# Performance work log

Measured on AMD Instinct MI355X. Metric: run time of the kernel, lower is better.

Reference implementation:

```python
"""Bidirectional hybrid encoder layer: sandwich-normalised parallel-branch token mixing.

One residual layer (DEPTH=1):
  h   = RMSNorm_pre(x)
  P   = h @ W_in                      (single combined input projection, columns partitioned)
  A   = bidirectional gated DeltaNet (8 heads, centred short conv on q/k/v, per-head decay,
        chunked WY delta rule, one scan per direction with its own decay/beta, directions summed)
        -> per-head RMSNorm * SiLU(z_A) -> W_proj_A (1024 -> D_MODEL)
  B   = bidirectional GLA (4 heads, low-rank data-dependent per-key-channel decay, chunked,
        one scan per direction with its own low-rank gate, directions summed)
        -> per-head RMSNorm * SiLU(g_B) -> W_proj_B (1024 -> D_MODEL)
  m   = sigmoid(gate_A) * A + sigmoid(gate_B) * B      (per-channel input-computed gates)
  out = x + RMSNorm_post(m @ W_out)

Inputs : x (BATCH, SEQ, D_MODEL) float32, plus per-layer parameters stacked on a leading DEPTH axis.
Output : (BATCH, SEQ, D_MODEL).
"""
import math
import jax, jax.numpy as jnp
from jax import lax
import numpy as np

D_MODEL = 1024
BATCH = 8
SEQ = 2048
DEPTH = 1

GDN_HEADS = 8
GDN_HEAD_DIM = 128
GDN_WIDTH = GDN_HEADS * GDN_HEAD_DIM
CONV_K = 5
GLA_HEADS = 4
GLA_KEY_DIM = D_MODEL // 2
GLA_VAL_DIM = D_MODEL
GLA_HEAD_V = GLA_VAL_DIM // GLA_HEADS
GLA_GATE_RANK = 16
GLA_GATE_NORMALIZER = 16.0
CHUNK = 64
NORM_EPS = 1e-6

IN_SIZES = [
    3 * GDN_WIDTH,
    GDN_WIDTH,
    GDN_HEADS,
    GDN_HEADS,
    GDN_HEADS,
    GDN_HEADS,
    GLA_KEY_DIM,
    GLA_KEY_DIM,
    GLA_VAL_DIM,
    GLA_VAL_DIM,
    GLA_GATE_RANK,
    GLA_GATE_RANK,
    D_MODEL,
    D_MODEL,
]
N_IN = int(sum(IN_SIZES))
IN_SPLITS = [int(s) for s in np.cumsum(IN_SIZES)[:-1]]


def rmsnorm(x, w):
    xf = x.astype(jnp.float32)
    y = xf * lax.rsqrt(jnp.mean(xf * xf, axis=-1, keepdims=True) + NORM_EPS)
    return (y * w.astype(jnp.float32)).astype(x.dtype)


def l2norm(x):
    return x * lax.rsqrt(jnp.sum(x * x, axis=-1, keepdims=True) + NORM_EPS)


def to_heads(x, n_heads):
    b, t, _ = x.shape
    return x.reshape(b, t, n_heads, -1).transpose(0, 2, 1, 3)


def from_heads(x):
    return x.transpose(0, 2, 1, 3)


def to_chunks(x):
    b, h, t = x.shape[:3]
    return x.reshape(b, h, t // CHUNK, CHUNK, *x.shape[3:])


def centred_depthwise_conv(x, w):
    c = x.shape[-1]
    return lax.conv_general_dilated(
        x, w[:, None, :].astype(x.dtype), window_strides=(1,),
        padding=[(CONV_K // 2, CONV_K // 2)],
        dimension_numbers=("NWC", "WIO", "NWC"), feature_group_count=c)


def gated_delta_rule(q, k, v, g, beta):
    """Chunked gated delta rule over one direction.
    S_t = a_t S_{t-1} (I - b_t k_t k_t^T) + b_t v_t k_t^T,  o_t = S_t q_t.
    q,k (B,H,T,Dk) l2-normalised; v (B,H,T,Dv); g = log a_t (B,H,T); beta (B,H,T)."""
    bsz, nh, t, dk = q.shape
    dv = v.shape[-1]
    q = to_chunks(q * (dk ** -0.5))
    k = to_chunks(k)
    v = to_chunks(v)
    beta = to_chunks(beta)
    g = jnp.cumsum(to_chunks(g), axis=-1)
    incl = jnp.tril(jnp.ones((CHUNK, CHUNK), dtype=bool))
    strict = jnp.tril(jnp.ones((CHUNK, CHUNK), dtype=bool), -1)
    diff = g[..., :, None] - g[..., None, :]
    decay = jnp.where(incl, jnp.exp(jnp.where(incl, diff, 0.0)), 0.0)
    kb = k * beta[..., None]
    lower = jnp.where(strict, jnp.einsum("bhnid,bhnjd->bhnij", kb, k) * decay, 0.0)
    rhs = jnp.concatenate([v * beta[..., None], kb * jnp.exp(g)[..., None]], axis=-1)
    sol = lax.linalg.triangular_solve(lower, rhs, left_side=True, lower=True,
                                      unit_diagonal=True)
    u, w = sol[..., :dv], sol[..., dv:]
    attn = jnp.einsum("bhnid,bhnjd->bhnij", q, k) * decay
    q_dec = q * jnp.exp(g)[..., None]
    g_last = g[..., -1]
    k_dec = k * jnp.exp(g_last[..., None] - g)[..., None]

    def step(S, inp):
        u_n, w_n, attn_n, qd_n, kd_n, gl_n = inp
        v_new = u_n - jnp.einsum("bhcd,bhde->bhce", w_n, S)
        o = (jnp.einsum("bhcd,bhde->bhce", qd_n, S)
             + jnp.einsum("bhij,bhje->bhie", attn_n, v_new))
        S = S * jnp.exp(gl_n)[..., None, None] + jnp.einsum("bhcd,bhce->bhde", kd_n, v_new)
        return S, o

    xs = tuple(jnp.moveaxis(a, 2, 0) for a in (u, w, attn, q_dec, k_dec, g_last))
    S0 = jnp.zeros((bsz, nh, dk, dv), q.dtype)
    _, o = lax.scan(step, S0, xs)
    return jnp.moveaxis(o, 0, 2).reshape(bsz, nh, t, dv)


def gla_chunked(q, k, v, gk):
    """Chunked gated linear attention over one direction.
    S_t = diag(exp(gk_t)) S_{t-1} + k_t v_t^T,  o_t = S_t^T q_t.
    q,k,gk (B,H,T,Dk); v (B,H,T,Dv)."""
    bsz, nh, t, dk = q.shape
    dv = v.shape[-1]
    q = to_chunks(q * (dk ** -0.5))
    k = to_chunks(k)
    v = to_chunks(v)
    G = jnp.cumsum(to_chunks(gk), axis=3)
    qg = q * jnp.exp(G)
    kg = k * jnp.exp(-G)
    incl = jnp.tril(jnp.ones((CHUNK, CHUNK), dtype=bool))
    attn = jnp.where(incl, jnp.einsum("bhnid,bhnjd->bhnij", qg, kg), 0.0)
    intra = jnp.einsum("bhnij,bhnje->bhnie", attn, v)
    G_last = G[..., -1, :]
    k_dec = k * jnp.exp(G_last[..., None, :] - G)

    def step(S, inp):
        qg_n, kd_n, v_n, gl_n = inp
        o = jnp.einsum("bhcd,bhde->bhce", qg_n, S)
        S = S * jnp.exp(gl_n)[..., :, None] + jnp.einsum("bhcd,bhce->bhde", kd_n, v_n)
        return S, o

    xs = tuple(jnp.moveaxis(a, 2, 0) for a in (qg, k_dec, v, G_last))
    S0 = jnp.zeros((bsz, nh, dk, dv), q.dtype)
    _, inter = lax.scan(step, S0, xs)
    o = jnp.moveaxis(inter, 0, 2) + intra
    return o.reshape(bsz, nh, t, dv)


def flip_t(a):
    return jnp.flip(a, axis=2)


def hybrid_layer(x, ln_pre_w, w_in, conv_w, a_log_fwd, a_log_bwd, dt_bias_fwd, dt_bias_bwd,
                 gdn_norm_w, w_proj_gdn, gk_w2_fwd, gk_b2_fwd, gk_w2_bwd, gk_b2_bwd,
                 gla_norm_w, w_proj_gla, w_out, ln_post_w):
    f32 = jnp.float32
    h = rmsnorm(x, ln_pre_w)
    proj = h @ w_in
    (qkv_a, z_a, a_f, a_b, b_f, b_b, q_b, k_b, v_b, g_b,
     r_f, r_b, gate_a, gate_b) = jnp.split(proj, IN_SPLITS, axis=-1)

    qkv_a = jax.nn.silu(centred_depthwise_conv(qkv_a, conv_w)).astype(f32)
    q_a, k_a, v_a = jnp.split(qkv_a, 3, axis=-1)
    q_a = l2norm(to_heads(q_a, GDN_HEADS))
    k_a = l2norm(to_heads(k_a, GDN_HEADS))
    v_a = to_heads(v_a, GDN_HEADS)
    lg_f = (-jnp.exp(a_log_fwd.astype(f32)) * jax.nn.softplus(a_f.astype(f32) + dt_bias_fwd.astype(f32))).transpose(0, 2, 1)
    lg_b = (-jnp.exp(a_log_bwd.astype(f32)) * jax.nn.softplus(a_b.astype(f32) + dt_bias_bwd.astype(f32))).transpose(0, 2, 1)
    beta_f = jax.nn.sigmoid(b_f.astype(f32)).transpose(0, 2, 1)
    beta_b = jax.nn.sigmoid(b_b.astype(f32)).transpose(0, 2, 1)
    o_a = (gated_delta_rule(q_a, k_a, v_a, lg_f, beta_f)
           + flip_t(gated_delta_rule(flip_t(q_a), flip_t(k_a), flip_t(v_a),
                                     flip_t(lg_b), flip_t(beta_b))))
    o_a = rmsnorm(from_heads(o_a), gdn_norm_w)
    o_a = o_a * jax.nn.silu(z_a.astype(f32)).reshape(o_a.shape)
    y_a = o_a.reshape(x.shape[0], x.shape[1], GDN_WIDTH).astype(x.dtype) @ w_proj_gdn

    q_bh = to_heads(q_b.astype(f32), GLA_HEADS)
    k_bh = to_heads(k_b.astype(f32), GLA_HEADS)
    v_bh = to_heads(v_b.astype(f32), GLA_HEADS)
    gk_f = jax.nn.log_sigmoid((r_f @ gk_w2_fwd + gk_b2_fwd).astype(f32)) / GLA_GATE_NORMALIZER
    gk_b = jax.nn.log_sigmoid((r_b @ gk_w2_bwd + gk_b2_bwd).astype(f32)) / GLA_GATE_NORMALIZER
    gk_f = to_heads(gk_f, GLA_HEADS)
    gk_b = to_heads(gk_b, GLA_HEADS)
    o_b = (gla_chunked(q_bh, k_bh, v_bh, gk_f)
           + flip_t(gla_chunked(flip_t(q_bh), flip_t(k_bh), flip_t(v_bh), flip_t(gk_b))))
    o_b = rmsnorm(from_heads(o_b), gla_norm_w)
    o_b = o_b * jax.nn.silu(g_b.astype(f32)).reshape(o_b.shape)
    y_b = o_b.reshape(x.shape[0], x.shape[1], GLA_VAL_DIM).astype(x.dtype) @ w_proj_gla

    merged = jax.nn.sigmoid(gate_a) * y_a + jax.nn.sigmoid(gate_b) * y_b
    out = merged @ w_out
    return x + rmsnorm(out, ln_post_w)


def setup_inputs(seed: int = 0) -> dict:
    key = jax.random.key(seed)
    ks = jax.random.split(key, 20)
    L, D = DEPTH, D_MODEL

    def nrm(k, shape, scale):
        return jax.random.normal(k, shape, jnp.float32) * scale

    def dt_bias(k):
        u = jax.random.uniform(k, (L, GDN_HEADS), jnp.float32)
        dt = jnp.exp(u * (math.log(0.1) - math.log(0.001)) + math.log(0.001))
        return dt + jnp.log(-jnp.expm1(-dt))

    def a_log(k):
        return jnp.log(jax.random.uniform(k, (L, GDN_HEADS), jnp.float32, 1.0, 16.0))

    return {
        "x": nrm(ks[0], (BATCH, SEQ, D), 1.0),
        "ln_pre_w": 1.0 + nrm(ks[1], (L, D), 0.02),
        "w_in": nrm(ks[2], (L, D, N_IN), D ** -0.5),
        "conv_w": nrm(ks[3], (L, CONV_K, 3 * GDN_WIDTH), CONV_K ** -0.5),
        "a_log_fwd": a_log(ks[4]),
        "a_log_bwd": a_log(ks[5]),
        "dt_bias_fwd": dt_bias(ks[6]),
        "dt_bias_bwd": dt_bias(ks[7]),
        "gdn_norm_w": 1.0 + nrm(ks[8], (L, GDN_HEAD_DIM), 0.02),
        "w_proj_gdn": nrm(ks[9], (L, GDN_WIDTH, D), GDN_WIDTH ** -0.5),
        "gk_w2_fwd": nrm(ks[10], (L, GLA_GATE_RANK, GLA_KEY_DIM), GLA_GATE_RANK ** -0.5),
        "gk_b2_fwd": nrm(ks[11], (L, GLA_KEY_DIM), 0.01),
        "gk_w2_bwd": nrm(ks[12], (L, GLA_GATE_RANK, GLA_KEY_DIM), GLA_GATE_RANK ** -0.5),
        "gk_b2_bwd": nrm(ks[13], (L, GLA_KEY_DIM), 0.01),
        "gla_norm_w": 1.0 + nrm(ks[14], (L, GLA_HEAD_V), 0.02),
        "w_proj_gla": nrm(ks[15], (L, GLA_VAL_DIM, D), GLA_VAL_DIM ** -0.5),
        "w_out": nrm(ks[16], (L, D, D), D ** -0.5),
        "ln_post_w": 1.0 + nrm(ks[17], (L, D), 0.02),
    }


def reference(x, ln_pre_w, w_in, conv_w, a_log_fwd, a_log_bwd, dt_bias_fwd, dt_bias_bwd,
              gdn_norm_w, w_proj_gdn, gk_w2_fwd, gk_b2_fwd, gk_w2_bwd, gk_b2_bwd,
              gla_norm_w, w_proj_gla, w_out, ln_post_w):
    h = x
    for l in range(DEPTH):
        h = hybrid_layer(h, ln_pre_w[l], w_in[l], conv_w[l], a_log_fwd[l], a_log_bwd[l],
                         dt_bias_fwd[l], dt_bias_bwd[l], gdn_norm_w[l], w_proj_gdn[l],
                         gk_w2_fwd[l], gk_b2_fwd[l], gk_w2_bwd[l], gk_b2_bwd[l],
                         gla_norm_w[l], w_proj_gla[l], w_out[l], ln_post_w[l])
    return h
```

## Files before the change

### kernel.hip

```cpp
#include <hip/hip_runtime.h>
#include <cstdio>
#include <cstdint>

#define GAS __attribute__((address_space(1)))
#define LAS __attribute__((address_space(3)))
typedef unsigned short bf16;
typedef unsigned v4u __attribute__((ext_vector_type(4)));
typedef unsigned v2u __attribute__((ext_vector_type(2)));
typedef float f32x4 __attribute__((ext_vector_type(4)));
#define LDS_WAIT() asm volatile("s_waitcnt lgkmcnt(0)" ::: "memory")

constexpr int BATCH = 8, SEQ = 2048, D = 1024, M = BATCH * SEQ, NIN = 9280;
constexpr float EPS = 1e-6f;
constexpr size_t MiB = 1 << 20;
constexpr int SRC_QKVA = 0, SRC_ZA = 3072, SRC_AF = 4096, SRC_QB = 4128, SRC_KB = 4640, SRC_VB = 5152, SRC_GB = 6176, SRC_RF = 7200, SRC_GA = 7232, SRC_GBm = 8256;

__device__ __forceinline__ unsigned f2bf(float f) { unsigned u = __builtin_bit_cast(unsigned, f); return (u + 0x7fffu + ((u >> 16) & 1u)) >> 16; }
__device__ __forceinline__ unsigned pk2(float lo, float hi) { return f2bf(lo) | (f2bf(hi) << 16); }
__device__ __forceinline__ float bf2f(unsigned short b) { return __builtin_bit_cast(float, (unsigned)b << 16); }
__device__ __forceinline__ float bflo(unsigned w) { return __builtin_bit_cast(float, w << 16); }
__device__ __forceinline__ float bfhi(unsigned w) { return __builtin_bit_cast(float, w & 0xffff0000u); }
__device__ __forceinline__ float sigmoidf_(float x) { return 1.0f / (1.0f + __expf(-x)); }
__device__ __forceinline__ float siluf_(float x) { return x / (1.0f + __expf(-x)); }
__device__ __forceinline__ float wave_sum(float v) {
#pragma unroll
    for (int o = 1; o < 64; o <<= 1) v += __shfl_xor(v, o);
    return v;
}
namespace pg8 {
#define PG8_LAS __attribute__((address_space(3)))
typedef unsigned short bf16_t;
typedef short bf16x8 __attribute__((ext_vector_type(8)));
typedef float f32x4 __attribute__((ext_vector_type(4)));
typedef unsigned u32x4 __attribute__((ext_vector_type(4)));
constexpr int BM = 256, BK = 64, HALF = 128, HTB = HALF * BK * 2  , STAGE_BYTES = 8 * HTB, NXCD = 8, WGM = 8;

__host__ __device__ __forceinline__ int lds_byte(int r, int c) { const int st = (r >> 4) * 2 + (c >> 5), rr = r & 15, cc = c & 31, ob = rr * 64 + cc * 2; return st * 1024 + (ob ^ (((ob >> 9) & 1) << 5)); }
__host__ __device__ __forceinline__ void stage_rc(int b, int& R, int& C) { const int st = b / 1024, sb = b % 1024, swz = sb ^ (((sb >> 9) & 1) << 5); R = (st >> 1) * 16 + swz / 64; C = (st & 1) * 32 + (swz % 64) / 2; }
__host__ __device__ __forceinline__ int perm32(int rho) { const int n = rho >> 4, i = rho & 15; return 8 * (i >> 2) + 4 * n + (i & 3); }

struct Unit { int pm, pn; };
struct Gemm { const bf16_t* A; const bf16_t* Bt; int M, N, K, pad_;
    const bf16_t* A1 = nullptr; const bf16_t* A2 = nullptr; const bf16_t* A3 = nullptr; int t1 = 1 << 30, t2 = 1 << 30, t3 = 1 << 30;
    __host__ __device__ __forceinline__ const char* atile(int pm, size_t tstep) const {
        if (pm < t1) return (const char*)A + (size_t)pm * tstep;
        if (pm < t2) return (const char*)A1 + (size_t)(pm - t1) * tstep;
        if (pm < t3) return (const char*)A2 + (size_t)(pm - t2) * tstep;
        return (const char*)A3 + (size_t)(pm - t3) * tstep; }
};

struct StaticOrder {
    int nM, nN, nwg, G, c;
    __host__ __device__ void init(int M, int N, int G_, int c_) { nM = M / BM; nN = N / BM; nwg = nM * nN; G = G_; c = c_; }
    __host__ __device__ bool next(int i, Unit& u) const {
        const long L = (long)i * G + c; if (L >= nwg) return false;
        int wgid = (int)L; { const int q = nwg / NXCD, r = nwg % NXCD, xcd = wgid % NXCD, off = wgid / NXCD; wgid = (xcd < r ? xcd * (q + 1) : r * (q + 1) + (xcd - r) * q) + off; }
        const int nig = WGM * nN, gid = wgid / nig, fm = gid * WGM, gsz = (nM - fm) < WGM ? (nM - fm) : WGM;
        u.pm = fm + ((wgid % nig) % gsz); u.pn = (wgid % nig) / gsz; return true;
    }
    __device__ __forceinline__ void a_ready(const Unit&) const {}
    __device__ __forceinline__ void done(const Unit&) const {}
};

__device__ __forceinline__ unsigned cvt_pk_bf16(float lo, float hi) { unsigned r; asm volatile("v_cvt_pk_bf16_f32 %0, %1, %2" : "=v"(r) : "v"(lo), "v"(hi)); return r; }
struct EpiBf16 {
    static constexpr bool PERM = true, AFTER_DRAIN = false;
    bf16_t* O; int ldc; int split_cols; size_t split_stride;
    __device__ __forceinline__ void operator()(const f32x4 (&acc)[2][2][4][2], const Unit& u, int wr, int wc, int fr, int fq) const {
        const int row0 = u.pm * BM + wr * 64 + fr; int colt = u.pn * BM; bf16_t* base = O;
        if (split_cols) { const int t = colt / split_cols; base += (size_t)t * split_stride; colt -= t * split_cols; }
        const int col0 = colt + wc * 32 + 8 * fq;
#pragma unroll
        for (int ai = 0; ai < 2; ++ai)
#pragma unroll
            for (int m = 0; m < 4; ++m) { bf16_t* rowp = base + (size_t)(row0 + ai * HALF + m * 16) * ldc + col0;
#pragma unroll
                for (int bj = 0; bj < 2; ++bj) { const f32x4 v0 = acc[ai][bj][m][0], v1 = acc[ai][bj][m][1];
                    u32x4 w; w.x = cvt_pk_bf16(v0[0], v0[1]); w.y = cvt_pk_bf16(v0[2], v0[3]); w.z = cvt_pk_bf16(v1[0], v1[1]); w.w = cvt_pk_bf16(v1[2], v1[3]);
                    *(u32x4*)(rowp + bj * HALF) = w; } }
    }
};
template <int MODE> struct EpiGate {
    static constexpr bool PERM = true, AFTER_DRAIN = false;
    bf16_t* O; const bf16_t* G; const bf16_t* Add; int ldc, pad_;
    __device__ __forceinline__ void operator()(const f32x4 (&acc)[2][2][4][2], const Unit& u, int wr, int wc, int fr, int fq) const {
        const int row0 = u.pm * BM + wr * 64 + fr; const int col0 = u.pn * BM + wc * 32 + 8 * fq;
#pragma unroll
        for (int ai = 0; ai < 2; ++ai)
#pragma unroll
            for (int m = 0; m < 4; ++m) { const size_t ro = (size_t)(row0 + ai * HALF + m * 16) * ldc + col0;
#pragma unroll
                for (int bj = 0; bj < 2; ++bj) { const f32x4 v0 = acc[ai][bj][m][0], v1 = acc[ai][bj][m][1];
                    const u32x4 gw = *(const u32x4*)(G + ro + bj * HALF);
                    float r[8]; const float a[8] = {v0[0], v0[1], v0[2], v0[3], v1[0], v1[1], v1[2], v1[3]};
#pragma unroll
                    for (int i = 0; i < 4; ++i) { const unsigned w = gw[i]; const float g0 = __builtin_bit_cast(float, w << 16), g1 = __builtin_bit_cast(float, w & 0xffff0000u);
                        if (MODE == 0) { r[2 * i] = a[2 * i] * __builtin_amdgcn_rcpf(1.0f + __builtin_amdgcn_exp2f(-1.4426950408889634f * g0)); r[2 * i + 1] = a[2 * i + 1] * __builtin_amdgcn_rcpf(1.0f + __builtin_amdgcn_exp2f(-1.4426950408889634f * g1)); }
                        else { r[2 * i] = g0 * a[2 * i] * __builtin_amdgcn_rcpf(1.0f + __builtin_amdgcn_exp2f(-1.4426950408889634f * a[2 * i])); r[2 * i + 1] = g1 * a[2 * i + 1] * __builtin_amdgcn_rcpf(1.0f + __builtin_amdgcn_exp2f(-1.4426950408889634f * a[2 * i + 1])); } }
                    if (Add) { const u32x4 aw = *(const u32x4*)(Add + ro + bj * HALF);
#pragma unroll
                        for (int i = 0; i < 4; ++i) { const unsigned w = aw[i]; r[2 * i] += __builtin_bit_cast(float, w << 16); r[2 * i + 1] += __builtin_bit_cast(float, w & 0xffff0000u); } }
                    u32x4 w; w.x = cvt_pk_bf16(r[0], r[1]); w.y = cvt_pk_bf16(r[2], r[3]); w.z = cvt_pk_bf16(r[4], r[5]); w.w = cvt_pk_bf16(r[6], r[7]);
                    *(u32x4*)(O + ro + bj * HALF) = w; } }
    }
};
struct EpiF32 {
    static constexpr bool PERM = false, AFTER_DRAIN = false;
    float* O; int ldc, pad_;
    __device__ __forceinline__ void operator()(const f32x4 (&acc)[2][2][4][2], const Unit& u, int wr, int wc, int fr, int fq) const {
        const int row0 = u.pm * BM + wr * 64 + fr; const int col0 = u.pn * BM + wc * 32 + 4 * fq;
#pragma unroll
        for (int ai = 0; ai < 2; ++ai)
#pragma unroll
            for (int m = 0; m < 4; ++m) { float* rowp = O + (size_t)(row0 + ai * HALF + m * 16) * ldc + col0;
#pragma unroll
                for (int bj = 0; bj < 2; ++bj)
#pragma unroll
                    for (int n = 0; n < 2; ++n) *(f32x4*)(rowp + bj * HALF + n * 16) = acc[ai][bj][m][n]; }
    }
};
struct EpiP1b {
    static constexpr bool PERM = true, AFTER_DRAIN = false;
    const bf16_t* ob; bf16_t* gates; size_t gate_stride; bf16_t* ob_out;
    __device__ __forceinline__ void operator()(const f32x4 (&acc)[2][2][4][2], const Unit& u, int wr, int wc, int fr, int fq) const {
        if (u.pn < 4) { EpiGate<1> E{ob_out, ob, nullptr, 1024, 0}; E(acc, u, wr, wc, fr, fq); }
        else { Unit v = u; v.pn = (u.pn - 4) & 3; EpiBf16 E{gates + (size_t)((u.pn - 4) >> 2) * gate_stride, 1024, 0, 0}; E(acc, v, wr, wc, fr, fq); }
    }
};
struct EpiRmsRes {
    static constexpr bool PERM = false, AFTER_DRAIN = true;
    const float* xres; const float* w; float* out; float* xbuf; unsigned* cnt;
    __device__ __forceinline__ void fused(f32x4 (&acc)[2][2][4][2], const Unit& u, int wr, int wc, int fr, int fq, PG8_LAS unsigned char* lds, int wid, int lane) const {
        PG8_LAS float* P = (PG8_LAS float*)lds;
        PG8_LAS float* R = (PG8_LAS float*)(lds + 4096);
#pragma unroll
        for (int ai = 0; ai < 2; ++ai)
#pragma unroll
            for (int m = 0; m < 4; ++m) { float s = 0.f;
#pragma unroll
                for (int bj = 0; bj < 2; ++bj)
#pragma unroll
                    for (int n = 0; n < 2; ++n) { const f32x4 x = acc[ai][bj][m][n]; s += (x[0] * x[0] + x[1] * x[1]) + (x[2] * x[2] + x[3] * x[3]); }
                s += __shfl_xor(s, 16); s += __shfl_xor(s, 32);
                if (fq == 0) P[(ai * HALF + wr * 64 + m * 16 + fr) * 4 + wc] = s; }
        asm volatile("s_waitcnt lgkmcnt(0)" ::: "memory"); __builtin_amdgcn_s_barrier(); asm volatile("" ::: "memory");
        const int row = wid * 32 + (lane & 31);
        if (lane < 32) { const f32x4 p = *(const PG8_LAS f32x4*)(P + row * 4);
            __hip_atomic_store(xbuf + (size_t)(u.pm * BM + row) * 4 + u.pn, (p[0] + p[1]) + (p[2] + p[3]), __ATOMIC_RELAXED, __HIP_MEMORY_SCOPE_AGENT); }
        asm volatile("s_waitcnt vmcnt(0)" ::: "memory");
        if (lane == 0) __hip_atomic_fetch_add(cnt + 64 * u.pm, 1u, __ATOMIC_RELAXED, __HIP_MEMORY_SCOPE_AGENT);
        if (wid == 0) {
            for (unsigned sp = 0; (unsigned)__builtin_amdgcn_readfirstlane((int)__hip_atomic_load(cnt + 64 * u.pm, __ATOMIC_RELAXED, __HIP_MEMORY_SCOPE_AGENT)) < 32u && sp < (1u << 22); ++sp) __builtin_amdgcn_s_sleep(2);
        }
        asm volatile("s_waitcnt vmcnt(0) lgkmcnt(0)" ::: "memory"); __builtin_amdgcn_s_barrier(); asm volatile("" ::: "memory");
        if (lane < 32) { const float* sl = xbuf + (size_t)(u.pm * BM + row) * 4; float t = 0.f;
#pragma unroll
            for (int i = 0; i < 4; ++i) t += __hip_atomic_load(sl + i, __ATOMIC_RELAXED, __HIP_MEMORY_SCOPE_AGENT);
            R[row] = 1.0f / sqrtf(t * (1.0f / 1024.0f) + 1e-6f); }
        asm volatile("s_waitcnt vmcnt(0) lgkmcnt(0)" ::: "memory"); __builtin_amdgcn_s_barrier(); asm volatile("" ::: "memory");
        const int col0 = u.pn * BM + wc * 32 + 4 * fq;
#pragma unroll
        for (int ai = 0; ai < 2; ++ai)
#pragma unroll
            for (int m = 0; m < 4; ++m) { const int r = ai * HALF + wr * 64 + m * 16 + fr; const float rs = R[r]; const size_t off = (size_t)(u.pm * BM + r) * 1024 + col0;
#pragma unroll
                for (int bj = 0; bj < 2; ++bj)
#pragma unroll
                    for (int n = 0; n < 2; ++n) { const int c = bj * HALF + n * 16; const f32x4 xv = *(const f32x4*)(xres + off + c); const f32x4 wv = *(const f32x4*)(w + col0 + c);
                        *(f32x4*)(out + off + c) = xv + acc[ai][bj][m][n] * rs * wv; }
                if (m & 1) asm volatile("" ::: "memory"); }
    }
};
struct PairOrder {
    StaticOrder S; int nM, nN;
    __host__ __device__ void init(int M, int N, int G_, int c_) { S.init(M, N, G_, c_); nM = M / BM; nN = N / BM; }
    __host__ __device__ bool next(int i, Unit& u) const { if (i > 1) return false; Unit b; if (!S.next(0, b)) return false; u.pm = b.pm + i * nM; u.pn = b.pn + i * nN; return true; }
    __device__ __forceinline__ void a_ready(const Unit&) const {}
    __device__ __forceinline__ void done(const Unit&) const {}
};
struct EpiMerge {
    static constexpr bool PERM = true, AFTER_DRAIN = false;
    bf16_t* m1; bf16_t* merged; const bf16_t* gates; size_t gate_stride; int nM, nN;
    __device__ __forceinline__ void operator()(const f32x4 (&acc)[2][2][4][2], const Unit& u, int wr, int wc, int fr, int fq) const {
        if (u.pm < nM) { EpiGate<0> E{m1, gates, nullptr, 1024, 0}; E(acc, u, wr, wc, fr, fq); }
        else { Unit v; v.pm = u.pm - nM; v.pn = u.pn - nN; EpiGate<0> E{merged, gates + gate_stride, m1, 1024, 0}; E(acc, v, wr, wc, fr, fq); }
    }
};
template <class Epi, class Sched, bool ALIGN_EPI = false, bool SP2 = false>
__device__ __forceinline__ void gemm_phase(PG8_LAS unsigned char* lds, const Gemm g, const Sched& S, const Epi& E) {
    int tid_l = threadIdx.x; asm volatile("" : "+v"(tid_l));
    const int tid = tid_l, wid = __builtin_amdgcn_readfirstlane(tid >> 6), lane = tid & 63, wr = wid >> 2, wc = wid & 3, fr = lane & 15, fq = lane >> 4;
    const int K = g.K, nt = K / BK;
    unsigned voffA[2], voffB[2];
#pragma unroll
    for (int i = 0; i < 2; ++i) { int R, C; stage_rc(tid * 16 + i * 8192, R, C); const int Rb = Epi::PERM ? ((R & ~31) + perm32(R & 31)) : R;
        voffA[i] = (unsigned)(R * K + C) * 2u; voffB[i] = (unsigned)(Rb * K + C) * 2u; }
    const size_t kstep = (size_t)(BK * 2);
    const size_t hstep = (size_t)HALF * K * 2;
    const size_t tstep = 2 * hstep;
    const unsigned ldsw = (unsigned)wid * 1024u;
    const int aoff = lds_byte(wr * 64 + fr, fq * 8), boff = lds_byte(wc * 32 + fr, fq * 8);
#define PG8_SA(b, h) (((b) * 2 + (h)) * HTB)
#define PG8_SB(b, h) ((4 + (b) * 2 + (h)) * HTB)
#define PG8_STAGE(bufoff, gbase, voff) do { _Pragma("unroll") for (int _i = 0; _i < 2; ++_i) \
        __builtin_amdgcn_global_load_lds((const unsigned*)((const char*)(gbase) + (voff)[_i]), (PG8_LAS unsigned*)(lds + (bufoff) + ldsw + _i * 8192), 16, 0, 0); } while (0)
#define PG8_LDA(dst, b, h) do { _Pragma("unroll") for (int m = 0; m < 4; ++m) _Pragma("unroll") for (int k = 0; k < 2; ++k) dst[m][k] = *(const PG8_LAS bf16x8*)(lds + PG8_SA(b, h) + aoff + m * 2048 + k * 1024); } while (0)
#define PG8_LDB(dst, b, h) do { _Pragma("unroll") for (int n = 0; n < 2; ++n) _Pragma("unroll") for (int k = 0; k < 2; ++k) dst[n][k] = *(const PG8_LAS bf16x8*)(lds + PG8_SB(b, h) + boff + n * 2048 + k * 1024); } while (0)
#define PG8_MMA(ai, bj, At, Bt) do { __builtin_amdgcn_s_setprio(1); _Pragma("unroll") for (int m = 0; m < 4; ++m) _Pragma("unroll") for (int n = 0; n < 2; ++n) _Pragma("unroll") for (int k = 0; k < 2; ++k) \
        acc[ai][bj][m][n] = __builtin_amdgcn_mfma_f32_16x16x32_bf16(Bt[n][k], At[m][k], acc[ai][bj][m][n], 0, 0, 0); __builtin_amdgcn_s_setprio(0); } while (0)
#define PG8_WAIT_V(n) asm volatile("s_waitcnt vmcnt(" #n ")" ::: "memory")
#define PG8_WAIT_L(n) asm volatile("s_waitcnt lgkmcnt(" #n ")" ::: "memory")
#define PG8_BAR __builtin_amdgcn_s_barrier()
#define PG8_SCHED __builtin_amdgcn_sched_barrier(0)
    Unit cur, nxt; int ui = 0;
    if (!S.next(0, cur)) return;
    f32x4 acc[2][2][4][2];
#pragma unroll
    for (int a = 0; a < 2; ++a)
#pragma unroll
        for (int b = 0; b < 2; ++b)
#pragma unroll
            for (int m = 0; m < 4; ++m)
#pragma unroll
                for (int n = 0; n < 2; ++n) acc[a][b][m][n] = (f32x4){0.f, 0.f, 0.f, 0.f};
    bf16x8 At[4][2], B0[2][2], B1[2][2];
    const char* cA = g.atile(cur.pm, tstep); const char* cB = (const char*)g.Bt + (size_t)cur.pn * tstep;
    S.a_ready(cur);
    if constexpr (SP2) {
        PG8_STAGE(PG8_SB(0, 0), cB, voffB); PG8_STAGE(PG8_SB(0, 1), cB + hstep, voffB); PG8_STAGE(PG8_SA(0, 0), cA, voffA); PG8_STAGE(PG8_SA(0, 1), cA + hstep, voffA);
        if (wr == 1) PG8_BAR;
        PG8_WAIT_V(2); PG8_BAR;
        PG8_STAGE(PG8_SB(1, 0), cB + kstep, voffB); PG8_STAGE(PG8_SA(1, 0), cA + kstep, voffA); PG8_STAGE(PG8_SB(1, 1), cB + hstep + kstep, voffB);
        PG8_WAIT_V(6); PG8_BAR;
    } else {
        PG8_STAGE(PG8_SB(0, 0), cB, voffB); PG8_STAGE(PG8_SA(0, 0), cA, voffA); PG8_STAGE(PG8_SB(0, 1), cB + hstep, voffB); PG8_STAGE(PG8_SA(0, 1), cA + hstep, voffA);
        if (wr == 1) PG8_BAR;
        PG8_WAIT_V(4); PG8_BAR;
        PG8_STAGE(PG8_SB(1, 0), cB + kstep, voffB); PG8_STAGE(PG8_SA(1, 0), cA + kstep, voffA); PG8_STAGE(PG8_SB(1, 1), cB + hstep + kstep, voffB);
        PG8_WAIT_V(6); PG8_BAR;
    }
    for (;;) {
        const bool has_next = S.next(ui + 1, nxt);
        const char* nA = has_next ? g.atile(nxt.pm, tstep) : cA; const char* nB = has_next ? (const char*)g.Bt + (size_t)nxt.pn * tstep : cB;
        for (int t = 0; t < nt; t += 2) {
            const bool last = (t == nt - 2);
            const char* a1 = cA + (size_t)(t + 1) * kstep;
            const char* a2 = last ? nA : cA + (size_t)(t + 2) * kstep; const char* b2 = last ? nB : cB + (size_t)(t + 2) * kstep;
            const char* a3 = a2 + kstep; const char* b3 = b2 + kstep;
            if (last && has_next) S.a_ready(nxt);
            if constexpr (SP2) {
            PG8_LDB(B0, 0, 0); PG8_LDB(B1, 0, 1); PG8_SCHED; PG8_LDA(At, 0, 0); PG8_STAGE(PG8_SA(1, 1), a1 + hstep, voffA);
            PG8_WAIT_V(8); PG8_WAIT_L(0); PG8_BAR; PG8_MMA(0, 0, At, B0); PG8_MMA(0, 1, At, B1); PG8_BAR; PG8_SCHED;
            PG8_LDA(At, 0, 1); PG8_STAGE(PG8_SB(0, 0), b2, voffB); PG8_STAGE(PG8_SB(0, 1), b2 + hstep, voffB); PG8_STAGE(PG8_SA(0, 0), a2, voffA);
            PG8_WAIT_V(8); PG8_WAIT_L(0); PG8_BAR; PG8_MMA(1, 0, At, B0); PG8_MMA(1, 1, At, B1); PG8_BAR; PG8_SCHED;
            PG8_LDB(B0, 1, 0); PG8_LDB(B1, 1, 1); PG8_SCHED; PG8_LDA(At, 1, 0); PG8_STAGE(PG8_SA(0, 1), a2 + hstep, voffA);
            PG8_WAIT_V(8); PG8_WAIT_L(0); PG8_BAR; PG8_MMA(0, 0, At, B0); PG8_MMA(0, 1, At, B1); PG8_BAR; PG8_SCHED;
            PG8_LDA(At, 1, 1); PG8_STAGE(PG8_SB(1, 0), b3, voffB); PG8_STAGE(PG8_SB(1, 1), b3 + hstep, voffB); PG8_STAGE(PG8_SA(1, 0), a3, voffA);
            PG8_WAIT_V(8); PG8_WAIT_L(0); PG8_BAR; PG8_MMA(1, 0, At, B0); PG8_MMA(1, 1, At, B1); PG8_BAR; PG8_SCHED;
            } else {
            PG8_LDB(B0, 0, 0); PG8_SCHED; PG8_LDA(At, 0, 0); PG8_STAGE(PG8_SA(1, 1), a1 + hstep, voffA);
            PG8_WAIT_L(8); PG8_BAR; PG8_WAIT_L(0); PG8_MMA(0, 0, At, B0); PG8_BAR; PG8_SCHED;
            PG8_LDB(B1, 0, 1); PG8_STAGE(PG8_SB(0, 0), b2, voffB);
            PG8_BAR; PG8_WAIT_L(0); PG8_MMA(0, 1, At, B1); PG8_BAR;
            PG8_LDA(At, 0, 1); PG8_STAGE(PG8_SA(0, 0), a2, voffA);
            PG8_BAR; PG8_WAIT_L(0); PG8_MMA(1, 0, At, B0); PG8_BAR; PG8_SCHED;
            PG8_STAGE(PG8_SB(0, 1), b2 + hstep, voffB);
            PG8_WAIT_V(6); PG8_BAR; PG8_MMA(1, 1, At, B1); PG8_BAR;
            PG8_LDB(B0, 1, 0); PG8_SCHED; PG8_LDA(At, 1, 0); PG8_STAGE(PG8_SA(0, 1), a2 + hstep, voffA);
            PG8_WAIT_L(8); PG8_BAR; PG8_WAIT_L(0); PG8_MMA(0, 0, At, B0); PG8_BAR; PG8_SCHED;
            PG8_LDB(B1, 1, 1); PG8_STAGE(PG8_SB(1, 0), b3, voffB);
            PG8_BAR; PG8_WAIT_L(0); PG8_MMA(0, 1, At, B1); PG8_BAR;
            PG8_LDA(At, 1, 1); PG8_STAGE(PG8_SA(1, 0), a3, voffA);
            PG8_BAR; PG8_WAIT_L(0); PG8_MMA(1, 0, At, B0); PG8_BAR; PG8_SCHED;
            PG8_STAGE(PG8_SB(1, 1), b3 + hstep, voffB);
            PG8_WAIT_V(6); PG8_BAR; PG8_MMA(1, 1, At, B1); PG8_BAR;
            }
        }
        if constexpr (ALIGN_EPI) { if (wr == 0) PG8_BAR; }
        if constexpr (!Epi::AFTER_DRAIN) { E(acc, cur, wr, wc, fr, fq); S.done(cur); }
        if (!has_next) break;
#pragma unroll
        for (int a = 0; a < 2; ++a)
#pragma unroll
            for (int b = 0; b < 2; ++b)
#pragma unroll
                for (int m = 0; m < 4; ++m)
#pragma unroll
                    for (int n = 0; n < 2; ++n) acc[a][b][m][n] = (f32x4){0.f, 0.f, 0.f, 0.f};
        cur = nxt; cA = nA; cB = nB; ++ui;
        if constexpr (ALIGN_EPI) { if (wr == 1) PG8_BAR; }
    }
    PG8_WAIT_V(0);
    if constexpr (!ALIGN_EPI) { if (wr == 0) PG8_BAR; }
    PG8_BAR;
    if constexpr (Epi::AFTER_DRAIN) { E.fused(acc, cur, wr, wc, fr, fq, lds, wid, lane); S.done(cur); }
#undef PG8_SA
#undef PG8_SB
#undef PG8_STAGE
#undef PG8_LDA
#undef PG8_LDB
#undef PG8_MMA
#undef PG8_WAIT_V
#undef PG8_WAIT_L
#undef PG8_BAR
#undef PG8_SCHED
}
}
typedef __bf16 bf16x2_t __attribute__((ext_vector_type(2)));
typedef float f32x2_t __attribute__((ext_vector_type(2)));
typedef short bf16x8 __attribute__((ext_vector_type(8)));
typedef float f32x16 __attribute__((ext_vector_type(16)));
#define MFMA32(a, b, c) __builtin_amdgcn_mfma_f32_32x32x16_bf16((a), (b), (c), 0, 0, 0)
__device__ __forceinline__ unsigned pkbf(float a, float b) { bf16x2_t v = __builtin_convertvector((f32x2_t){a, b}, bf16x2_t); return __builtin_bit_cast(unsigned, v); }
__device__ __forceinline__ bf16x8 pack8(const f32x16& x, int s) { v4u p; p.x = pkbf(x[8 * s], x[8 * s + 1]); p.y = pkbf(x[8 * s + 2], x[8 * s + 3]); p.z = pkbf(x[8 * s + 4], x[8 * s + 5]); p.w = pkbf(x[8 * s + 6], x[8 * s + 7]); return __builtin_bit_cast(bf16x8, p); }
__device__ __forceinline__ f32x16 zero16() { f32x16 z;
#pragma unroll
    for (int i = 0; i < 16; ++i) z[i] = 0.f; return z; }
constexpr int CHUNK = 64, NCH = SEQ / CHUNK;
constexpr float QSCALE = 0.08838834764831845f;
__device__ __forceinline__ void glds_blocks(LAS unsigned char* dst, const unsigned char* src, int nblk, int wv, int nw, int lane) {
    for (int b = wv; b < nblk; b += nw)
        __builtin_amdgcn_global_load_lds((const unsigned*)(src + (size_t)b * 1024 + lane * 16), (LAS unsigned*)(dst + b * 1024), 16, 0, 0);
}
__device__ __forceinline__ void glds_blocks_asm(LAS unsigned char* dst, const unsigned char* src, int nblk, int wv, int nw, int lane) {
    for (int b = wv; b < nblk; b += nw) {
        const unsigned la = (unsigned)(size_t)(dst + b * 1024);
        asm volatile("s_mov_b32 m0, %1\n\ts_nop 0\n\tglobal_load_lds_dwordx4 %0, off" :: "v"(src + (size_t)b * 1024 + lane * 16), "s"(la) : "memory");
    }
}
__device__ __forceinline__ bf16x8 lds_frag(const LAS unsigned char* base, int blk, int lane) { return *(const LAS bf16x8*)(base + blk * 1024 + lane * 16); }

namespace gdn {
constexpr int B_KA = 0, B_QA = 16384, B_SC = 32768, B_KT = 34816, B_TBF = 51200, B_AF = 59392, B_TBB = 67584, B_AB = 75776, B_VT = 83968, BLOB = 100352;
constexpr int XBLK = 34, YBLK = 32;
}

__device__ __forceinline__ float row16_sum(float v) {
    v += __builtin_bit_cast(float, __builtin_amdgcn_mov_dpp(__builtin_bit_cast(int, v), 0xB1, 0xF, 0xF, true));
    v += __builtin_bit_cast(float, __builtin_amdgcn_mov_dpp(__builtin_bit_cast(int, v), 0x4E, 0xF, 0xF, true));
    v += __builtin_bit_cast(float, __builtin_amdgcn_mov_dpp(__builtin_bit_cast(int, v), 0x141, 0xF, 0xF, true));
    v += __builtin_bit_cast(float, __builtin_amdgcn_mov_dpp(__builtin_bit_cast(int, v), 0x140, 0xF, 0xF, true));
    return v;
}
__device__ __forceinline__ float quad_sum(float v) {
    v += __builtin_bit_cast(float, __builtin_amdgcn_mov_dpp(__builtin_bit_cast(int, v), 0xB1, 0xF, 0xF, true));
    v += __builtin_bit_cast(float, __builtin_amdgcn_mov_dpp(__builtin_bit_cast(int, v), 0x4E, 0xF, 0xF, true));
    return v;
}
struct GdnPrepArgs {
    const bf16 *pq, *pk, *pv;
    const float* small;
    const float* conv_w;
    const float *a_log_f, *a_log_b, *dtb_f, *dtb_b;
    unsigned char* blob;
    int nseq, pad_;
};
namespace gdn {
constexpr int L_PRE = 0, L_QN = 52224, L_KN = L_QN + 17408, L_SC = L_KN + 17408, L_LPF = L_SC + 1024, L_LPB = L_LPF + 16384, L_AF = L_LPB + 16384, L_AB = L_AF + 9216, L_TBF = L_AB + 9216, L_TBB = L_TBF + 9216, L_END = L_TBB + 9216;
static_assert(L_END <= 160 * 1024 - 256, "gdn prep LDS");
constexpr int QS_ = 272, AS_ = 144;

__device__ __forceinline__ v4u frag_rm_perm(const LAS unsigned char* img, int st, int rt, int ks, int lane) {
    const int r = lane & 31, hh = lane >> 5; const LAS unsigned char* p = img + (32 * rt + r) * st + (16 * ks + 4 * hh) * 2;
    const v2u lo = *(const LAS v2u*)p, hi = *(const LAS v2u*)(p + 16);
    return (v4u){lo.x, lo.y, hi.x, hi.y};
}
__device__ __forceinline__ v4u frag_tr_perm(const LAS unsigned char* img, int st, int rt, int ks, int lane) {
    const int r = lane & 31, hh = lane >> 5; const LAS unsigned char* p = img + (16 * ks + 4 * hh) * st + (32 * rt + r) * 2;
    unsigned short e[8];
#pragma unroll
    for (int j = 0; j < 8; ++j) e[j] = *(const LAS unsigned short*)(p + (8 * (j >> 2) + (j & 3)) * st);
    return (v4u){(unsigned)e[0] | ((unsigned)e[1] << 16), (unsigned)e[2] | ((unsigned)e[3] << 16), (unsigned)e[4] | ((unsigned)e[5] << 16), (unsigned)e[6] | ((unsigned)e[7] << 16)};
}
__device__ __forceinline__ v4u frag16_rm(const LAS unsigned char* img, int st, int rt, int ks, int lane) {
    const int r = lane & 15, q = lane >> 4; const LAS unsigned char* p = img + (16 * rt + r) * st + (32 * ks + 4 * q) * 2;
    const v2u lo = *(const LAS v2u*)p, hi = *(const LAS v2u*)(p + 32);
    return (v4u){lo.x, lo.y, hi.x, hi.y};
}
__device__ __forceinline__ v4u frag16_tr(const LAS unsigned char* img, int st, int rt, int ks, int lane) {
    const int r = lane & 15, q = lane >> 4; const LAS unsigned char* p = img + (32 * ks + 4 * q) * st + (16 * rt + r) * 2;
    unsigned short e[8];
#pragma unroll
    for (int j = 0; j < 8; ++j) e[j] = *(const LAS unsigned short*)(p + (16 * (j >> 2) + (j & 3)) * st);
    return (v4u){(unsigned)e[0] | ((unsigned)e[1] << 16), (unsigned)e[2] | ((unsigned)e[3] << 16), (unsigned)e[4] | ((unsigned)e[5] << 16), (unsigned)e[6] | ((unsigned)e[7] << 16)};
}
}

#define LBAR() do { asm volatile("s_waitcnt lgkmcnt(0)" ::: "memory"); __builtin_amdgcn_s_barrier(); asm volatile("" ::: "memory"); } while (0)
__device__ __forceinline__ void gdn_prep_issue(LAS unsigned char* lds, const GdnPrepArgs& A, int unit, int w, int lane, const unsigned char* zero_page) {
    using namespace gdn;
    const int n = unit % NCH, h = (unit / NCH) % 8, sq = unit / (NCH * 8); const size_t row0 = (size_t)sq * SEQ; const int t0 = n * CHUNK;
    for (int q4 = w; q4 < 51; q4 += 8) {
        const int seg = q4 * 4 + (lane >> 4), r = seg / 3, m = seg % 3, tl = t0 - 2 + r;
        const bf16* pmat = A.pq + (size_t)m * (size_t)(A.pk - A.pq);
        const unsigned char* src = (tl >= 0 && tl < SEQ) ? (const unsigned char*)(pmat + (row0 + tl) * 1024 + h * 128) : zero_page;
        __builtin_amdgcn_global_load_lds((const unsigned*)(src + (lane & 15) * 16), (LAS unsigned*)(lds + L_PRE + q4 * 1024), 16, 0, 0);
    }
}
__device__ __forceinline__ f32x4 gdn_prep_scal(const GdnPrepArgs& A, int unit, int lane) {
    const int n = unit % NCH, h = (unit / NCH) % 8, sq = unit / (NCH * 8);
    const float* sm = A.small + ((size_t)sq * SEQ + n * CHUNK + lane) * 64;
    return (f32x4){sm[h], sm[8 + h], sm[16 + h], sm[24 + h]};
}
__device__ __forceinline__ void gdn_prep_phase(LAS unsigned char* lds, const GdnPrepArgs& A, int bid, int G, const unsigned char* zero_page) {
    using namespace gdn;
    int tid_l = threadIdx.x; asm volatile("" : "+v"(tid_l));
    const int tid = tid_l, lane = tid & 63, w = __builtin_amdgcn_readfirstlane(tid >> 6);
    const int nunits = A.nseq * 8 * NCH; const int pflg = A.pad_;
    int unit = bid;
    f32x4 smn = (f32x4){0.f, 0.f, 0.f, 0.f};
    if (unit < nunits) { gdn_prep_issue(lds, A, unit, w, lane, zero_page); if (w == 0) smn = gdn_prep_scal(A, unit, lane); }
  for (; unit < nunits; unit += G) {
    const int h = (unit / NCH) % 8;
    unsigned char* blob = A.blob + (size_t)unit * BLOB;
    if (w == 0) {
        const float xf = smn.x + A.dtb_f[h], xb = smn.y + A.dtb_b[h];
        const float spf = xf > 20.f ? xf : 0.6931471805599453f * __builtin_amdgcn_logf(1.0f + __builtin_amdgcn_exp2f(1.4426950408889634f * xf));
        const float spb = xb > 20.f ? xb : 0.6931471805599453f * __builtin_amdgcn_logf(1.0f + __builtin_amdgcn_exp2f(1.4426950408889634f * xb));
        const float gf = -__expf(A.a_log_f[h]) * spf, gb = -__expf(A.a_log_b[h]) * spb;
        float pf = gf, pb = gb;
#define SCAN_STEP(ctrl, rmask) do { pf += __builtin_bit_cast(float, __builtin_amdgcn_update_dpp(0, __builtin_bit_cast(int, pf), ctrl, rmask, 0xf, false)); \
                                     pb += __builtin_bit_cast(float, __builtin_amdgcn_update_dpp(0, __builtin_bit_cast(int, pb), ctrl, rmask, 0xf, false)); } while (0)
        SCAN_STEP(0x111, 0xf); SCAN_STEP(0x112, 0xf); SCAN_STEP(0x114, 0xf); SCAN_STEP(0x118, 0xf); SCAN_STEP(0x142, 0xa); SCAN_STEP(0x143, 0xc);
#undef SCAN_STEP
        const float totb = __builtin_bit_cast(float, __builtin_amdgcn_readlane(__builtin_bit_cast(int, pb), 63));
        const float gcf = pf, gcb = totb - pb + gb;
        LAS float* sc = (LAS float*)(lds + L_SC);
        sc[lane] = gcf; sc[64 + lane] = gcb; sc[128 + lane] = sigmoidf_(smn.z); sc[192 + lane] = sigmoidf_(smn.w);
        float* gsc = (float*)(blob + B_SC); if (pflg & 8) gsc = (float*)(lds + L_LPF);
        const float glf = __builtin_bit_cast(float, __builtin_amdgcn_readlane(__builtin_bit_cast(int, pf), 63)), glb = totb;
        gsc[lane] = gcf; gsc[64 + lane] = gcb; gsc[128 + lane] = __expf(gcf); gsc[192 + lane] = __expf(gcb); gsc[256 + lane] = __expf(glf - gcf); gsc[320 + lane] = __expf(glb - gcb);
        if (lane < 2) gsc[384 + lane] = __expf(lane ? glb : glf);
    }
    __syncthreads();
    if (!(pflg & 32)) {
        const int p0 = 8 * w;
#pragma unroll
        for (int m = 0; m < 3; ++m) {
            float wc[5][2];
#pragma unroll
            for (int tau = 0; tau < 5; ++tau) { const f32x2_t t2 = *(const f32x2_t*)(A.conv_w + tau * 3072 + m * 1024 + h * 128 + 2 * lane); wc[tau][0] = t2.x; wc[tau][1] = t2.y; }
            float in[12][2];
#pragma unroll
            for (int i = 0; i < 12; ++i) { const unsigned u = *(const LAS unsigned*)(lds + L_PRE + ((p0 + i) * 3 + m) * 256 + lane * 4); in[i][0] = bflo(u); in[i][1] = bfhi(u); }
            float y[8][2];
#pragma unroll
            for (int pp = 0; pp < 8; ++pp)
#pragma unroll
                for (int c = 0; c < 2; ++c) { float s = 0.f;
#pragma unroll
                    for (int tau = 0; tau < 5; ++tau) s += wc[tau][c] * in[pp + tau][c];
                    y[pp][c] = s * __builtin_amdgcn_rcpf(1.0f + __builtin_amdgcn_exp2f(-1.4426950408889634f * s)); }
            if (m < 2) {
#pragma unroll
                for (int pp = 0; pp < 8; ++pp) { float ss = row16_sum(y[pp][0] * y[pp][0] + y[pp][1] * y[pp][1]); ss += __shfl_xor(ss, 16); ss += __shfl_xor(ss, 32); const float rn = __builtin_amdgcn_rsqf(ss + EPS);
                    *(LAS unsigned*)(lds + (m == 0 ? L_QN : L_KN) + (p0 + pp) * QS_ + lane * 4) = pkbf(y[pp][0] * rn, y[pp][1] * rn); }
            } else {
#pragma unroll
                for (int c = 0; c < 2; ++c) { v4u o; o.x = pkbf(y[0][c], y[1][c]); o.y = pkbf(y[2][c], y[3][c]); o.z = pkbf(y[4][c], y[5][c]); o.w = pkbf(y[6][c], y[7][c]);
                    if (!(pflg & 8)) *(v4u*)(blob + B_VT + (2 * lane + c) * 128 + p0 * 2) = o; }
            }
        }
    }
    __syncthreads();
    { const int un = unit + G; if (un < nunits) { gdn_prep_issue(lds, A, un, w, lane, zero_page); if (w == 0) smn = gdn_prep_scal(A, un, lane); } }
    {
        const int which = w >> 2, rt = (w >> 1) & 1, ct = w & 1, r = lane & 31, hh = lane >> 5;
        const LAS unsigned char* ia = lds + (which ? L_QN : L_KN) + (32 * rt + r) * QS_ + 16 * hh;
        const LAS unsigned char* ib = lds + L_KN + (32 * ct + r) * QS_ + 16 * hh;
        f32x16 acc = zero16();
#pragma unroll
        for (int ks = 0; ks < 8; ++ks) acc = MFMA32(*(const LAS bf16x8*)(ia + 32 * ks), *(const LAS bf16x8*)(ib + 32 * ks), acc);
        const LAS float* sc = (const LAS float*)(lds + L_SC);
        const int j = 32 * ct + r; const float gfj = sc[j], gbj = sc[64 + j];
#pragma unroll
        for (int reg = 0; reg < 16; ++reg) {
            const int i = 32 * rt + (reg & 3) + 8 * (reg >> 2) + 4 * hh; const float val = acc[reg];
            const float ef = __expf(sc[i] - gfj), eb = __expf(sc[64 + i] - gbj);
            if (which == 0) {
                const float lf = (i > j) ? sc[128 + i] * val * ef : 0.f, lb = (i < j) ? sc[192 + i] * val * eb : 0.f;
                ((LAS float*)(lds + L_LPF))[i * 64 + (j & 3) * 16 + (j >> 2)] = lf;
                const int i2 = 63 - i, j2 = 63 - j;
                ((LAS float*)(lds + L_LPB))[i2 * 64 + (j2 & 3) * 16 + (j2 >> 2)] = lb;
            } else {
                const float af = (i >= j) ? QSCALE * val * ef : 0.f, ab = (i <= j) ? QSCALE * val * eb : 0.f;
                *(LAS unsigned short*)(lds + L_AF + i * AS_ + j * 2) = (unsigned short)(pkbf(af, 0.f) & 0xffffu);
                *(LAS unsigned short*)(lds + L_AB + i * AS_ + j * 2) = (unsigned short)(pkbf(ab, 0.f) & 0xffffu);
            }
        }
    }
    LBAR();
    if (!(pflg & 16)) {
        const int dir = w >> 2, li = (w & 3) * 64 + lane, j = li >> 2, q = li & 3;
        const LAS float* LP = (const LAS float*)(lds + (dir ? L_LPB : L_LPF)) + q * 16;
        float t[16];
#pragma unroll
        for (int a = 0; a < 16; ++a) t[a] = 0.f;
        f32x4 lq[3][4];
#define SOLVE_LD(i_) do { _Pragma("unroll") for (int a4 = 0; a4 < ((i_) + 15) / 16; ++a4) lq[(i_) % 3][a4] = *(const LAS f32x4*)(LP + (i_) * 64 + 4 * a4); } while (0)
        SOLVE_LD(0); SOLVE_LD(1);
#pragma unroll
        for (int i = 0; i < 64; ++i) {
            if (i + 2 < 48) SOLVE_LD(i + 2);
            else if (i + 1 >= 48 && i + 1 < 64) SOLVE_LD(i + 1);
            float p0 = 0.f, p1 = 0.f;
#pragma unroll
            for (int a4 = 0; a4 < (i + 15) / 16; ++a4) { const f32x4 lv = lq[i % 3][a4];
                p0 = __builtin_fmaf(lv.x, t[4 * a4], p0); p1 = __builtin_fmaf(lv.y, t[4 * a4 + 1], p1); p0 = __builtin_fmaf(lv.z, t[4 * a4 + 2], p0); p1 = __builtin_fmaf(lv.w, t[4 * a4 + 3], p1); }
            float p = quad_sum(p0 + p1);
            const float ti = (i == j ? 1.f : 0.f) - p;
            if (q == (i & 3)) t[i >> 2] = ti;
            __builtin_amdgcn_sched_barrier(0);
        }
#undef SOLVE_LD
        const LAS float* sc = (const LAS float*)(lds + L_SC);
        if (dir == 0) { const float bj = sc[128 + j];
#pragma unroll
            for (int a = 0; a < 16; ++a) *(LAS unsigned short*)(lds + L_TBF + (4 * a + q) * AS_ + j * 2) = (unsigned short)(pkbf(t[a] * bj, 0.f) & 0xffffu);
        } else { const int jo = 63 - j; const float bj = sc[192 + jo];
#pragma unroll
            for (int a = 0; a < 16; ++a) *(LAS unsigned short*)(lds + L_TBB + (63 - (4 * a + q)) * AS_ + jo * 2) = (unsigned short)(pkbf(t[a] * bj, 0.f) & 0xffffu);
        }
    }
    LBAR();
    if (!(pflg & 64)) for (int blk = w; blk < 80; blk += 8) {
        v4u f; int off;
        if (blk < 16)      { f = frag16_rm(lds + L_KN, QS_, blk >> 2, blk & 3, lane); off = B_KA + blk * 1024; }
        else if (blk < 32) { const int b = blk - 16; f = frag16_rm(lds + L_QN, QS_, b >> 2, b & 3, lane); off = B_QA + b * 1024; }
        else if (blk < 48) { const int b = blk - 32; f = frag16_tr(lds + L_KN, QS_, b >> 1, b & 1, lane); off = B_KT + b * 1024; }
        else { const int b = blk - 48, wh = b >> 3, bb = b & 7; const int lo = wh == 0 ? L_TBF : wh == 1 ? L_AF : wh == 2 ? L_TBB : L_AB;
               f = frag16_rm(lds + lo, AS_, bb >> 1, bb & 1, lane); off = B_TBF + b * 1024; }
        if (!(pflg & 8)) *(v4u*)(blob + off + lane * 16) = f; else asm volatile("" :: "v"(f));
    }
    LBAR();
  }
}
struct GdnChainArgs {
    const unsigned char* blob;
    unsigned char* stg;
    unsigned* flag;
    int nseq, flags;
};
namespace gdn { constexpr int C_Y = XBLK * 1024, C_BUF = C_Y + YBLK * 1024, C_END = 2 * C_BUF; }
#define CHAIN_SPIN_CAP (1u << 22)
#define MFMA16(a, b, c) __builtin_amdgcn_mfma_f32_16x16x32_bf16((a), (b), (c), 0, 0, 0)
__device__ __forceinline__ bf16x8 pack16(const f32x4& a, const f32x4& b) { v4u p; p.x = pkbf(a.x, a.y); p.y = pkbf(a.z, a.w); p.z = pkbf(b.x, b.y); p.w = pkbf(b.z, b.w); return __builtin_bit_cast(bf16x8, p); }

__device__ __forceinline__ void gdn_chain_unit(LAS unsigned char* lds, const GdnChainArgs& A, int item) {
    using namespace gdn;
    int tid_l = threadIdx.x; asm volatile("" : "+v"(tid_l));
    const int tid = tid_l, lane = tid & 63, w = __builtin_amdgcn_readfirstlane(tid >> 6);
    const int r = lane & 15, q = lane >> 4;
    const int c = item & 1, h = (item >> 1) & 7, sq = item >> 4; const int flags = A.flags;
    const size_t unit0 = (size_t)(sq * 8 + h) * NCH;
    const f32x4 z4 = (f32x4){0.f, 0.f, 0.f, 0.f};
    f32x4 S[8];
#pragma unroll
    for (int t = 0; t < 8; ++t) S[t] = z4;
    v2u vnext[4];
    unsigned long long pwn[4]; bool have = false; unsigned fnext = 0u;
#define GDN_ISSUE(s_, buf_) do { const int n_ = c ? NCH - 1 - (s_) : (s_); const unsigned char* bl_ = A.blob + (unit0 + n_) * BLOB; LAS unsigned char* d_ = lds + (buf_) * C_BUF; \
        { const unsigned char* vp_ = bl_ + B_VT + (16 * w + r) * 128 + 8 * q; _Pragma("unroll") for (int i = 0; i < 4; ++i) vnext[i] = *(const v2u*)(vp_ + 32 * i); } \
        if (!(flags & 4)) { glds_blocks_asm(d_, bl_, XBLK, w, 8, lane); \
            if (c == 0) glds_blocks_asm(d_ + C_Y, bl_ + B_KT, YBLK, w, 8, lane); \
            else { glds_blocks_asm(d_ + C_Y, bl_ + B_KT, 16, w, 8, lane); glds_blocks_asm(d_ + C_Y + 16384, bl_ + B_TBB, 16, w, 8, lane); } } } while (0)
    GDN_ISSUE(0, 0);
    __builtin_amdgcn_s_waitcnt(0x0F70);
    __syncthreads();
    for (int s = 0; s < NCH; ++s) {
        const int n = c ? NCH - 1 - s : s;
        v2u vcur[4];
#pragma unroll
        for (int i = 0; i < 4; ++i) vcur[i] = vnext[i];
        unsigned long long* sp = (unsigned long long*)(A.stg + (unit0 + n) * 16384 + w * 2048) + lane;
        unsigned* fl = A.flag + (unit0 + n) * 8 + w;
        unsigned long long pw[4];
        if (s >= NCH / 2 && !(flags & 1)) {
            if (have) {
#pragma unroll
                for (int i = 0; i < 4; ++i) pw[i] = pwn[i];
            } else {
                for (unsigned sp_ = 0; __builtin_amdgcn_readfirstlane((int)__hip_atomic_load(fl, __ATOMIC_RELAXED, __HIP_MEMORY_SCOPE_AGENT)) == 0 && sp_ < CHAIN_SPIN_CAP; ++sp_) __builtin_amdgcn_s_sleep(2);
#pragma unroll
                for (int i = 0; i < 4; ++i) pw[i] = __hip_atomic_load(sp + i * 64, __ATOMIC_RELAXED, __HIP_MEMORY_SCOPE_AGENT);
                __builtin_amdgcn_s_waitcnt(0x0F70);
            }
        }
        have = false;
        if (s + 1 >= NCH / 2 && s + 1 < NCH && !(flags & 1) && __builtin_amdgcn_readfirstlane((int)fnext) != 0) {
            const int n1 = c ? NCH - 2 - s : s + 1; const unsigned long long* sp1 = (const unsigned long long*)(A.stg + (unit0 + n1) * 16384 + w * 2048) + lane;
#pragma unroll
            for (int i = 0; i < 4; ++i) pwn[i] = __hip_atomic_load(sp1 + i * 64, __ATOMIC_RELAXED, __HIP_MEMORY_SCOPE_AGENT);
            have = true;
        }
        if (s + 2 >= NCH / 2 && s + 2 < NCH && !(flags & 1)) { const int n2 = c ? NCH - 3 - s : s + 2; fnext = __hip_atomic_load(A.flag + (unit0 + n2) * 8 + w, __ATOMIC_RELAXED, __HIP_MEMORY_SCOPE_AGENT); }
        if (s + 1 < NCH) GDN_ISSUE(s + 1, (s + 1) & 1);
        const LAS unsigned char* X = lds + (s & 1) * C_BUF; const LAS unsigned char* Y = X + C_Y; const LAS unsigned char* YT = Y + 16384;
        const LAS float* sc = (const LAS float*)(X + B_SC);
        bf16x8 sb[4];
#pragma unroll
        for (int k = 0; k < 4; ++k) sb[k] = pack16(S[2 * k], S[2 * k + 1]);
        f32x4 KS[4], QS[4];
#pragma unroll
        for (int rt = 0; rt < 4; ++rt) { KS[rt] = z4; QS[rt] = z4; }
        {
            constexpr int R = 8; bf16x8 ring[R];
#define G1_LD(i_) lds_frag(X + (((i_) & 1) ? B_QA : B_KA), ((i_) >> 3) * 4 + (((i_) >> 1) & 3), lane)
#pragma unroll
            for (int i = 0; i < R; ++i) ring[i] = G1_LD(i);
#pragma unroll
            for (int i = 0; i < 32; ++i) { const int rt = i >> 3, ks = (i >> 1) & 3;
                if (i & 1) QS[rt] = MFMA16(ring[i % R], sb[ks], QS[rt]); else KS[rt] = MFMA16(ring[i % R], sb[ks], KS[rt]);
                if (i + R < 32) ring[i % R] = G1_LD(i + R);
                __builtin_amdgcn_sched_barrier(0); }
#undef G1_LD
        }
#pragma unroll
        for (int rt = 0; rt < 4; ++rt) { const v2u vv = vcur[rt]; const f32x4 ev = *(const LAS f32x4*)(sc + 128 + c * 64 + 16 * rt + 4 * q);
            KS[rt].x = bflo(vv.x) - ev.x * KS[rt].x; KS[rt].y = bfhi(vv.x) - ev.y * KS[rt].y; KS[rt].z = bflo(vv.y) - ev.z * KS[rt].z; KS[rt].w = bfhi(vv.y) - ev.w * KS[rt].w; }
        bf16x8 rb[2] = {pack16(KS[0], KS[1]), pack16(KS[2], KS[3])};
        f32x4 vn[4];
#pragma unroll
        for (int rt = 0; rt < 4; ++rt) vn[rt] = z4;
        {   constexpr int R = 8; bf16x8 ring[R];
#pragma unroll
            for (int i = 0; i < R; ++i) ring[i] = lds_frag(YT, i, lane);
#pragma unroll
            for (int i = 0; i < 8; ++i) { vn[i >> 1] = MFMA16(ring[i], rb[i & 1], vn[i >> 1]); __builtin_amdgcn_sched_barrier(0); }
        }
        bf16x8 vb[2] = {pack16(vn[0], vn[1]), pack16(vn[2], vn[3])};
        f32x4 (&o)[4] = QS;
#pragma unroll
        for (int rt = 0; rt < 4; ++rt) { const f32x4 ev = *(const LAS f32x4*)(sc + 128 + c * 64 + 16 * rt + 4 * q);
            o[rt].x *= QSCALE * ev.x; o[rt].y *= QSCALE * ev.y; o[rt].z *= QSCALE * ev.z; o[rt].w *= QSCALE * ev.w; }
        {   constexpr int R = 8; bf16x8 ring[R];
#pragma unroll
            for (int i = 0; i < R; ++i) ring[i] = lds_frag(YT + 8192, i, lane);
#pragma unroll
            for (int i = 0; i < 8; ++i) { o[i >> 1] = MFMA16(ring[i], vb[i & 1], o[i >> 1]); __builtin_amdgcn_sched_barrier(0); }
        }
        if (!(flags & 1)) {
            if (s < NCH / 2) {
#pragma unroll
                for (int rt = 0; rt < 4; ++rt) __hip_atomic_store(sp + rt * 64, (unsigned long long)pkbf(o[rt].x, o[rt].y) | ((unsigned long long)pkbf(o[rt].z, o[rt].w) << 32), __ATOMIC_RELAXED, __HIP_MEMORY_SCOPE_AGENT);
            } else {
#pragma unroll
                for (int rt = 0; rt < 4; ++rt) { const unsigned plo = (unsigned)pw[rt], phi = (unsigned)(pw[rt] >> 32);
                    __hip_atomic_store(sp + rt * 64, (unsigned long long)pkbf(o[rt].x + bflo(plo), o[rt].y + bfhi(plo)) | ((unsigned long long)pkbf(o[rt].z + bflo(phi), o[rt].w + bfhi(phi)) << 32), __ATOMIC_RELAXED, __HIP_MEMORY_SCOPE_AGENT); }
            }
        }
#pragma unroll
        for (int rt = 0; rt < 4; ++rt) { const f32x4 ev = *(const LAS f32x4*)(sc + 256 + c * 64 + 16 * rt + 4 * q);
            vn[rt].x *= ev.x; vn[rt].y *= ev.y; vn[rt].z *= ev.z; vn[rt].w *= ev.w; }
        vb[0] = pack16(vn[0], vn[1]); vb[1] = pack16(vn[2], vn[3]);
        const float egl = sc[384 + c];
#pragma unroll
        for (int t = 0; t < 8; ++t) { S[t].x *= egl; S[t].y *= egl; S[t].z *= egl; S[t].w *= egl; }
        {   constexpr int R = 8; bf16x8 ring[R];
#pragma unroll
            for (int i = 0; i < R; ++i) ring[i] = lds_frag(Y, i, lane);
#pragma unroll
            for (int i = 0; i < 16; ++i) { S[i >> 1] = MFMA16(ring[i % R], vb[i & 1], S[i >> 1]); if (i + R < 16) ring[i % R] = lds_frag(Y, i + R, lane); __builtin_amdgcn_sched_barrier(0); }
        }
        __builtin_amdgcn_s_waitcnt(0x0F70);
        if (!(flags & 1) && lane == 0) __hip_atomic_store(fl, s < NCH / 2 ? 1u : 2u, __ATOMIC_RELAXED, __HIP_MEMORY_SCOPE_AGENT);
        __syncthreads();
    }
#undef GDN_ISSUE
}
namespace gla {
constexpr int B_QGF = 0, B_QGB = 16384, B_SC = 32768, B_KDTF = 33792, B_KDTB = 50176, BLOBA = 66560;
constexpr int B_VB = 0, B_INTRA = 32768, BLOBB = 65536;
constexpr int L_R = 0, L_QGF = 8192, L_KGF = L_QGF + 17408, L_KDF = L_KGF + 17408, L_QGB = L_KDF + 17408, L_KGB = L_QGB + 17408, L_KDB = L_KGB + 17408, L_V = L_KDB + 17408, L_TOT = L_V + 33792, L_AS = L_TOT + 4096, L_END = L_AS + 9216;
static_assert(L_END <= 160 * 1024 - 256, "gla prep LDS");
constexpr int QS_ = 272, VS_ = 528, AS_ = 144;
constexpr int C_X = 0, C_Y = 17408, C_CHAIN = 66560, C_EG = 2 * C_CHAIN, C_END = C_EG + 1024;
__device__ __forceinline__ v4u frag_tr_nat(const LAS unsigned char* img, int st, int colbase, int ks, int lane) {
    const int r = lane & 31, hh = lane >> 5; const LAS unsigned char* p = img + (16 * ks + 8 * hh) * st + (colbase + r) * 2;
    unsigned short e[8];
#pragma unroll
    for (int j = 0; j < 8; ++j) e[j] = *(const LAS unsigned short*)(p + j * st);
    return (v4u){(unsigned)e[0] | ((unsigned)e[1] << 16), (unsigned)e[2] | ((unsigned)e[3] << 16), (unsigned)e[4] | ((unsigned)e[5] << 16), (unsigned)e[6] | ((unsigned)e[7] << 16)};
}
__device__ __forceinline__ float logsig2(float x) { const float xc = fminf(fmaxf(x, -60.f), 60.f); return -__builtin_amdgcn_logf(1.0f + __builtin_amdgcn_exp2f(-1.4426950408889634f * xc)); }
}

struct GlaPrepArgs {
    const bf16* qk;
    const bf16* vb;
    const float* small;
    const float *w2f, *b2f, *w2b, *b2b;
    unsigned char* blobA;
    unsigned char* blobB;
    int nseq, pad_;
};

__device__ __forceinline__ void gla_prep_phase(LAS unsigned char* lds, const GlaPrepArgs& A, int bid, int G) {
    using namespace gla;
    int tid_l = threadIdx.x; asm volatile("" : "+v"(tid_l));
    const int tid = tid_l, lane = tid & 63, w = __builtin_amdgcn_readfirstlane(tid >> 6);
    const int nunits = A.nseq * 4 * NCH;
    f32x4 pr; v4u pv[4], pq[2], pk[2];
#define GLA_PREFETCH(u_) do { const int n_ = (u_) % NCH, h_ = ((u_) / NCH) % 4, sq_ = (u_) / (NCH * 4); const size_t r_ = (size_t)sq_ * SEQ + n_ * CHUNK; \
        pr = *(const f32x4*)(A.small + (r_ + (tid >> 3)) * 64 + 32 + (tid & 7) * 4); \
        _Pragma("unroll") for (int i = 0; i < 4; ++i) { const int id = i * 512 + tid; pv[i] = *(const v4u*)(A.vb + (r_ + (id >> 5)) * 1024 + h_ * 256 + (id & 31) * 8); } \
        _Pragma("unroll") for (int i = 0; i < 2; ++i) { const int id = i * 512 + tid; const bf16* qp_ = A.qk + (r_ + (id >> 4)) * 1024 + h_ * 128 + (id & 15) * 8; pq[i] = *(const v4u*)qp_; pk[i] = *(const v4u*)(qp_ + 512); } } while (0)
    int unit = bid;
    if (unit < nunits) GLA_PREFETCH(unit);
  for (; unit < nunits; unit += G) {
    const int h = (unit / NCH) % 4;
    unsigned char* blob = A.blobA + (size_t)unit * BLOBA; unsigned char* blobB = A.blobB + (size_t)unit * BLOBB;
    *(LAS f32x4*)(lds + L_R + (tid >> 3) * 128 + (tid & 7) * 16) = pr;
#pragma unroll
    for (int i = 0; i < 4; ++i) { const int id = i * 512 + tid; *(LAS v4u*)(lds + L_V + (id >> 5) * VS_ + (id & 31) * 16) = pv[i]; }
#pragma unroll
    for (int i = 0; i < 2; ++i) { const int id = i * 512 + tid; *(LAS v4u*)(lds + L_QGF + (id >> 4) * QS_ + (id & 15) * 16) = pq[i]; *(LAS v4u*)(lds + L_KGF + (id >> 4) * QS_ + (id & 15) * 16) = pk[i]; }
    LBAR();
    {
        const int dd = tid & 127, pg = tid >> 7, d = h * 128 + dd;
        float wf[16], wb[16];
#pragma unroll
        for (int i = 0; i < 16; ++i) { wf[i] = A.w2f[i * 512 + d]; wb[i] = A.w2b[i * 512 + d]; }
        const float bf_ = A.b2f[d], bb_ = A.b2b[d];
        float lf[16], lb[16];
#pragma unroll
        for (int pp = 0; pp < 16; ++pp) {
            const LAS float* rr = (const LAS float*)(lds + L_R) + (pg * 16 + pp) * 32;
            float xf = bf_, xb = bb_;
#pragma unroll
            for (int i4 = 0; i4 < 4; ++i4) { const f32x4 a = *(const LAS f32x4*)(rr + 4 * i4), b = *(const LAS f32x4*)(rr + 16 + 4 * i4);
                xf += a.x * wf[4 * i4] + a.y * wf[4 * i4 + 1] + a.z * wf[4 * i4 + 2] + a.w * wf[4 * i4 + 3];
                xb += b.x * wb[4 * i4] + b.y * wb[4 * i4 + 1] + b.z * wb[4 * i4 + 2] + b.w * wb[4 * i4 + 3]; }
            lf[pp] = logsig2(xf) * (1.f / 16.f); lb[pp] = logsig2(xb) * (1.f / 16.f);
        }
#pragma unroll
        for (int pp = 1; pp < 16; ++pp) lf[pp] += lf[pp - 1];
#pragma unroll
        for (int pp = 14; pp >= 0; --pp) lb[pp] += lb[pp + 1];
        LAS float* tot = (LAS float*)(lds + L_TOT);
        tot[pg * 128 + dd] = lf[15]; tot[512 + pg * 128 + dd] = lb[0];
        LBAR();
        float offf = 0.f, offb = 0.f, glf = 0.f, glb = 0.f;
#pragma unroll
        for (int g = 0; g < 4; ++g) { const float tf = tot[g * 128 + dd], tb = tot[512 + g * 128 + dd]; glf += tf; glb += tb; if (g < pg) offf += tf; if (g > pg) offb += tb; }
        const float eglf = __builtin_amdgcn_exp2f(glf), eglb = __builtin_amdgcn_exp2f(glb);
        if (pg == 0) { float* sc = (float*)(blob + B_SC); sc[dd] = eglf; sc[128 + dd] = eglb; }
#pragma unroll
        for (int pp = 0; pp < 16; ++pp) {
            const int o = (pg * 16 + pp) * QS_ + dd * 2;
            const float qv = bf2f(*(const LAS unsigned short*)(lds + L_QGF + o)) * QSCALE, kv = bf2f(*(const LAS unsigned short*)(lds + L_KGF + o));
            const float ef = __builtin_amdgcn_exp2f(lf[pp] + offf), eb = __builtin_amdgcn_exp2f(lb[pp] + offb);
            const float rf = __builtin_amdgcn_rcpf(ef), rb = __builtin_amdgcn_rcpf(eb);
            *(LAS unsigned short*)(lds + L_QGF + o) = (unsigned short)(pkbf(qv * ef, 0.f) & 0xffffu);
            *(LAS unsigned short*)(lds + L_KGF + o) = (unsigned short)(pkbf(kv * rf, 0.f) & 0xffffu);
            *(LAS unsigned short*)(lds + L_KDF + o) = (unsigned short)(pkbf(kv * rf * eglf, 0.f) & 0xffffu);
            *(LAS unsigned short*)(lds + L_QGB + o) = (unsigned short)(pkbf(qv * eb, 0.f) & 0xffffu);
            *(LAS unsigned short*)(lds + L_KGB + o) = (unsigned short)(pkbf(kv * rb, 0.f) & 0xffffu);
            *(LAS unsigned short*)(lds + L_KDB + o) = (unsigned short)(pkbf(kv * rb * eglb, 0.f) & 0xffffu);
        }
    }
    LBAR();
    { const int un = unit + G; if (un < nunits) GLA_PREFETCH(un); }
    if (w < 4) {
        const int rt = w >> 1, ct = w & 1, r = lane & 31, hh = lane >> 5;
        f32x16 af = zero16(), ab = zero16();
        if (rt >= ct) { const LAS unsigned char* ia = lds + L_QGF + (32 * rt + r) * QS_ + 16 * hh; const LAS unsigned char* ib = lds + L_KGF + (32 * ct + r) * QS_ + 16 * hh;
#pragma unroll
            for (int ks = 0; ks < 8; ++ks) af = MFMA32(*(const LAS bf16x8*)(ia + 32 * ks), *(const LAS bf16x8*)(ib + 32 * ks), af); }
        if (rt <= ct) { const LAS unsigned char* ia = lds + L_QGB + (32 * rt + r) * QS_ + 16 * hh; const LAS unsigned char* ib = lds + L_KGB + (32 * ct + r) * QS_ + 16 * hh;
#pragma unroll
            for (int ks = 0; ks < 8; ++ks) ab = MFMA32(*(const LAS bf16x8*)(ia + 32 * ks), *(const LAS bf16x8*)(ib + 32 * ks), ab); }
        const int j = 32 * ct + r;
#pragma unroll
        for (int reg = 0; reg < 16; ++reg) { const int i = 32 * rt + (reg & 3) + 8 * (reg >> 2) + 4 * hh;
            const float val = (i >= j ? af[reg] : 0.f) + (i <= j ? ab[reg] : 0.f);
            *(LAS unsigned short*)(lds + L_AS + i * AS_ + j * 2) = (unsigned short)(pkbf(val, 0.f) & 0xffffu); }
    } else {
        for (int blk = w - 4; blk < 64; blk += 4) {
            const int wh = blk >> 4, b = blk & 15; v4u f; int off;
            if (wh == 0)      { f = gdn::frag_rm_perm(lds + L_QGF, QS_, b >> 3, b & 7, lane); off = B_QGF; }
            else if (wh == 1) { f = gdn::frag_rm_perm(lds + L_QGB, QS_, b >> 3, b & 7, lane); off = B_QGB; }
            else if (wh == 2) { f = frag_tr_nat(lds + L_KDF, QS_, 32 * (b >> 2), b & 3, lane); off = B_KDTF; }
            else              { f = frag_tr_nat(lds + L_KDB, QS_, 32 * (b >> 2), b & 3, lane); off = B_KDTB; }
            *(v4u*)(blob + off + b * 1024 + lane * 16) = f;
        }
    }
    LBAR();
    {
        const int ct = w, r = lane & 31, hh = lane >> 5;
        f32x16 o[2] = {zero16(), zero16()};
#pragma unroll
        for (int ks = 0; ks < 4; ++ks) {
            const v4u fb = frag_tr_nat(lds + L_V, VS_, 32 * ct, ks, lane);
            *(v4u*)(blobB + B_VB + (ct * 4 + ks) * 1024 + lane * 16) = fb;
            const bf16x8 bfr = __builtin_bit_cast(bf16x8, fb);
#pragma unroll
            for (int rt = 0; rt < 2; ++rt) o[rt] = MFMA32(*(const LAS bf16x8*)(lds + L_AS + (32 * rt + r) * AS_ + (16 * ks + 8 * hh) * 2), bfr, o[rt]);
        }
        unsigned long long* ip = (unsigned long long*)(blobB + B_INTRA) + (size_t)ct * 512 + lane;
#pragma unroll
        for (int rt = 0; rt < 2; ++rt)
#pragma unroll
            for (int g = 0; g < 4; ++g) ip[(rt * 4 + g) * 64] = (unsigned long long)pkbf(o[rt][4 * g], o[rt][4 * g + 1]) | ((unsigned long long)pkbf(o[rt][4 * g + 2], o[rt][4 * g + 3]) << 32);
    }
    LBAR();
  }
#undef GLA_PREFETCH
}

struct GlaChainArgs {
    const unsigned char* blobA;
    const unsigned char* blobB;
    unsigned char* stg;
    unsigned* flag;
    int nseq, flags;
};
namespace gla { constexpr int CB_Y = 17408, CB_BUF = 66560, CB_END = 2 * CB_BUF; }
__device__ __forceinline__ void gla_chain_unit(LAS unsigned char* lds, const GlaChainArgs& A, int item) {
    using namespace gla;
    int tid_l = threadIdx.x; asm volatile("" : "+v"(tid_l));
    const int tid = tid_l, lane = tid & 63, w = __builtin_amdgcn_readfirstlane(tid >> 6);
    const int hh = lane >> 5;
    const int c = item & 1, h = (item >> 1) & 3, sq = item >> 3; const int flags = A.flags;
    const size_t unit0 = (size_t)(sq * 4 + h) * NCH;
    f32x16 S[4];
#pragma unroll
    for (int t = 0; t < 4; ++t) S[t] = zero16();
    unsigned long long pwn[8]; bool have = false; unsigned fnext = 0u;
#define GLA_ISSUE(s_, buf_) do { if (!(flags & 4)) { const int n_ = c ? NCH - 1 - (s_) : (s_); const unsigned char* bl_ = A.blobA + (unit0 + n_) * BLOBA; const unsigned char* bb_ = A.blobB + (unit0 + n_) * BLOBB; \
        LAS unsigned char* d_ = lds + (buf_) * CB_BUF; glds_blocks_asm(d_, bl_ + (c ? B_QGB : B_QGF), 16, w, 8, lane); if (w == 7) glds_blocks_asm(d_ + 16384, bl_ + B_SC, 1, 0, 1, lane); \
        glds_blocks_asm(d_ + CB_Y, bl_ + (c ? B_KDTB : B_KDTF), 16, w, 8, lane); glds_blocks_asm(d_ + CB_Y + 16384, bb_ + B_VB, 32, w, 8, lane); } } while (0)
    GLA_ISSUE(0, 0);
    __builtin_amdgcn_s_waitcnt(0x0F70);
    __syncthreads();
    for (int s = 0; s < NCH; ++s) {
        const int n = c ? NCH - 1 - s : s;
        unsigned long long* sp = (unsigned long long*)(A.stg + (unit0 + n) * 32768) + (size_t)w * 512 + lane;
        unsigned* fl = A.flag + (unit0 + n) * 8 + w;
        unsigned long long pw[8];
        if (s >= NCH / 2 && !(flags & 1)) {
            if (have) {
#pragma unroll
                for (int i = 0; i < 8; ++i) pw[i] = pwn[i];
            } else {
                for (unsigned sp_ = 0; __builtin_amdgcn_readfirstlane((int)__hip_atomic_load(fl, __ATOMIC_RELAXED, __HIP_MEMORY_SCOPE_AGENT)) == 0 && sp_ < CHAIN_SPIN_CAP; ++sp_) __builtin_amdgcn_s_sleep(2);
#pragma unroll
                for (int i = 0; i < 8; ++i) pw[i] = __hip_atomic_load(sp + i * 64, __ATOMIC_RELAXED, __HIP_MEMORY_SCOPE_AGENT);
                __builtin_amdgcn_s_waitcnt(0x0F70);
            }
        }
        have = false;
        if (s + 1 >= NCH / 2 && s + 1 < NCH && !(flags & 1) && __builtin_amdgcn_readfirstlane((int)fnext) != 0) {
            const int n1 = c ? NCH - 2 - s : s + 1; const unsigned long long* sp1 = (const unsigned long long*)(A.stg + (unit0 + n1) * 32768) + (size_t)w * 512 + lane;
#pragma unroll
            for (int i = 0; i < 8; ++i) pwn[i] = __hip_atomic_load(sp1 + i * 64, __ATOMIC_RELAXED, __HIP_MEMORY_SCOPE_AGENT);
            have = true;
        }
        if (s + 2 >= NCH / 2 && s + 2 < NCH && !(flags & 1)) { const int n2 = c ? NCH - 3 - s : s + 2; fnext = __hip_atomic_load(A.flag + (unit0 + n2) * 8 + w, __ATOMIC_RELAXED, __HIP_MEMORY_SCOPE_AGENT); }
        if (s + 1 < NCH) GLA_ISSUE(s + 1, (s + 1) & 1);
        const LAS unsigned char* X = lds + (s & 1) * CB_BUF; const LAS unsigned char* Y = X + CB_Y;
        const LAS float* EG = (const LAS float*)(X + 16384) + c * 128;
        bf16x8 sb[8];
#pragma unroll
        for (int t = 0; t < 4; ++t) { sb[2 * t] = pack8(S[t], 0); sb[2 * t + 1] = pack8(S[t], 1); }
        f32x16 o[2] = {zero16(), zero16()};
        {   constexpr int R = 6; bf16x8 ring[R];
#pragma unroll
            for (int i = 0; i < R; ++i) ring[i] = lds_frag(X, i, lane);
#pragma unroll
            for (int i = 0; i < 16; ++i) { o[i >> 3] = MFMA32(ring[i % R], sb[i & 7], o[i >> 3]); if (i + R < 16) ring[i % R] = lds_frag(X, i + R, lane); __builtin_amdgcn_sched_barrier(0); }
        }
        if (!(flags & 1)) {
            if (s < NCH / 2) {
#pragma unroll
                for (int rt = 0; rt < 2; ++rt)
#pragma unroll
                    for (int g = 0; g < 4; ++g) __hip_atomic_store(sp + (rt * 4 + g) * 64, (unsigned long long)pkbf(o[rt][4 * g], o[rt][4 * g + 1]) | ((unsigned long long)pkbf(o[rt][4 * g + 2], o[rt][4 * g + 3]) << 32), __ATOMIC_RELAXED, __HIP_MEMORY_SCOPE_AGENT);
            } else {
#pragma unroll
                for (int rt = 0; rt < 2; ++rt)
#pragma unroll
                    for (int g = 0; g < 4; ++g) { const unsigned plo = (unsigned)pw[rt * 4 + g], phi = (unsigned)(pw[rt * 4 + g] >> 32);
                        __hip_atomic_store(sp + (rt * 4 + g) * 64, (unsigned long long)pkbf(o[rt][4 * g] + bflo(plo), o[rt][4 * g + 1] + bfhi(plo)) | ((unsigned long long)pkbf(o[rt][4 * g + 2] + bflo(phi), o[rt][4 * g + 3] + bfhi(phi)) << 32), __ATOMIC_RELAXED, __HIP_MEMORY_SCOPE_AGENT); }
            }
        }
        {
            bf16x8 bfr[4];
#pragma unroll
            for (int ks = 0; ks < 4; ++ks) bfr[ks] = lds_frag(Y + 16384, w * 4 + ks, lane);
#pragma unroll
            for (int t = 0; t < 4; ++t)
#pragma unroll
                for (int g = 0; g < 4; ++g) { const f32x4 ev = *(const LAS f32x4*)(EG + 32 * t + 8 * g + 4 * hh);
                    S[t][4 * g] *= ev.x; S[t][4 * g + 1] *= ev.y; S[t][4 * g + 2] *= ev.z; S[t][4 * g + 3] *= ev.w; }
            constexpr int R = 5; bf16x8 ring[R];
#pragma unroll
            for (int i = 0; i < R; ++i) ring[i] = lds_frag(Y, i, lane);
#pragma unroll
            for (int i = 0; i < 16; ++i) { S[i >> 2] = MFMA32(ring[i % R], bfr[i & 3], S[i >> 2]); if (i + R < 16) ring[i % R] = lds_frag(Y, i + R, lane); __builtin_amdgcn_sched_barrier(0); }
        }
        __builtin_amdgcn_s_waitcnt(0x0F70);
        if (!(flags & 1) && lane == 0) __hip_atomic_store(fl, s < NCH / 2 ? 1u : 2u, __ATOMIC_RELAXED, __HIP_MEMORY_SCOPE_AGENT);
        __syncthreads();
    }
#undef GLA_ISSUE
}

template <int NC, bool S16>
__device__ __forceinline__ void p4_unit(LAS unsigned char* lds, const unsigned char* slot, const unsigned char* intra, const bf16* zg, const float* nw, bf16* out, const unsigned* done) {
    int tid_l = threadIdx.x; asm volatile("" : "+v"(tid_l));
    const int tid = tid_l, lane = tid & 63, w = __builtin_amdgcn_readfirstlane(tid >> 6), r = lane & 31, hh = lane >> 5;
    constexpr int ST = NC * 2 + 16, NB = (NC / 32) * 8, CPR = NC / 8;
    if (done) {
        for (unsigned sp_ = 0; sp_ < (1u << 22); ++sp_) { const unsigned f = lane < 8 ? __hip_atomic_load(done + lane, __ATOMIC_RELAXED, __HIP_MEMORY_SCOPE_AGENT) : 2u; if (__all(f == 2u)) break; __builtin_amdgcn_s_sleep(8); }
    }
    for (int b = w; b < NB; b += 8) {
        const unsigned long long v = __hip_atomic_load((const unsigned long long*)slot + b * 64 + lane, __ATOMIC_RELAXED, __HIP_MEMORY_SCOPE_AGENT);
        float x0 = bflo((unsigned)v), x1 = bfhi((unsigned)v), x2 = bflo((unsigned)(v >> 32)), x3 = bfhi((unsigned)(v >> 32));
        if (intra) { const unsigned long long iv = ((const unsigned long long*)intra)[b * 64 + lane];
            x0 += bflo((unsigned)iv); x1 += bfhi((unsigned)iv); x2 += bflo((unsigned)(iv >> 32)); x3 += bfhi((unsigned)(iv >> 32)); }
        int row, col;
        if (S16) { row = 16 * (b & 3) + 4 * (lane >> 4); col = 16 * (b >> 2) + (lane & 15); }
        else { row = 32 * ((b >> 2) & 1) + 8 * (b & 3) + 4 * hh; col = 32 * (b >> 3) + r; }
        LAS unsigned char* p = lds + row * ST + col * 2;
        const unsigned a = pkbf(x0, x1), bq = pkbf(x2, x3);
        *(LAS unsigned short*)p = (unsigned short)(a & 0xffffu); *(LAS unsigned short*)(p + ST) = (unsigned short)(a >> 16);
        *(LAS unsigned short*)(p + 2 * ST) = (unsigned short)(bq & 0xffffu); *(LAS unsigned short*)(p + 3 * ST) = (unsigned short)(bq >> 16);
    }
    __syncthreads();
#pragma unroll
    for (int it = 0; it < (64 * CPR) / 512; ++it) {
        const int idx = it * 512 + tid, row = idx / CPR, ch = idx % CPR;
        const v4u xw = *(const LAS v4u*)(lds + row * ST + ch * 16);
        float x[8] = {bflo(xw.x), bfhi(xw.x), bflo(xw.y), bfhi(xw.y), bflo(xw.z), bfhi(xw.z), bflo(xw.w), bfhi(xw.w)};
        float ss = 0.f;
#pragma unroll
        for (int i = 0; i < 8; ++i) ss += x[i] * x[i];
        ss = row16_sum(ss);
        if (NC == 256) ss += __shfl_xor(ss, 16);
        const float rstd = 1.0f / sqrtf(ss * (1.0f / NC) + EPS);
        f32x4 w0 = *(const f32x4*)(nw + ch * 8), w1 = *(const f32x4*)(nw + ch * 8 + 4);
        if (zg) { const v4u zw = *(const v4u*)(zg + (size_t)row * 1024 + ch * 8);
            const float z[8] = {bflo(zw.x), bfhi(zw.x), bflo(zw.y), bfhi(zw.y), bflo(zw.z), bfhi(zw.z), bflo(zw.w), bfhi(zw.w)};
            w0.x *= z[0] * __builtin_amdgcn_rcpf(1.0f + __expf(-z[0])); w0.y *= z[1] * __builtin_amdgcn_rcpf(1.0f + __expf(-z[1])); w0.z *= z[2] * __builtin_amdgcn_rcpf(1.0f + __expf(-z[2])); w0.w *= z[3] * __builtin_amdgcn_rcpf(1.0f + __expf(-z[3]));
            w1.x *= z[4] * __builtin_amdgcn_rcpf(1.0f + __expf(-z[4])); w1.y *= z[5] * __builtin_amdgcn_rcpf(1.0f + __expf(-z[5])); w1.z *= z[6] * __builtin_amdgcn_rcpf(1.0f + __expf(-z[6])); w1.w *= z[7] * __builtin_amdgcn_rcpf(1.0f + __expf(-z[7])); }
        v4u o; o.x = pkbf(x[0] * rstd * w0.x, x[1] * rstd * w0.y); o.y = pkbf(x[2] * rstd * w0.z, x[3] * rstd * w0.w); o.z = pkbf(x[4] * rstd * w1.x, x[5] * rstd * w1.y); o.w = pkbf(x[6] * rstd * w1.z, x[7] * rstd * w1.w);
        *(v4u*)(out + (size_t)row * 1024 + ch * 8) = o;
    }
    __syncthreads();
}
#define XB_TMO      128
#define XB_XCNT(j)  (256  + 64 * (j))
#define XB_XSUB(j)  (1280 + 64 * (j))
#define XB_XGEN(j)  (2304 + 64 * (j))
#define XB_TOP      3328
#define XB_TOPGEN   3392
#define XCD_BAR_WORDS 3456
#define XB_SPIN_CAP (1u << 18)

__device__ __forceinline__ unsigned xb_ld(unsigned* p)              { return __hip_atomic_load(p, __ATOMIC_RELAXED, __HIP_MEMORY_SCOPE_AGENT); }
__device__ __forceinline__ unsigned xb_add(unsigned* p, unsigned v) { return __hip_atomic_fetch_add(p, v, __ATOMIC_RELAXED, __HIP_MEMORY_SCOPE_AGENT); }
__device__ __forceinline__ unsigned xb_xcc_id() { return (unsigned)__builtin_amdgcn_s_getreg((3 << 11) | 20) & 0xFu; }
#define XB_SPIN(cond, bar) do { unsigned _sp = 0; while (cond) { __builtin_amdgcn_s_sleep(1); \
    if ((++_sp & 255u) == 0u) { if (xb_ld(&(bar)[XB_TMO])) break; if (_sp > XB_SPIN_CAP) { atomicAdd(&(bar)[XB_TMO], 1u); break; } } } } while (0)

struct XcdBarrier {
    unsigned* bar; unsigned x;
    volatile LAS unsigned* st;
};

__device__ __forceinline__ XcdBarrier xcd_barrier_post(unsigned* bar, volatile LAS unsigned* st) {
    XcdBarrier b; b.bar = bar; b.x = xb_xcc_id(); b.st = st;
    if (threadIdx.x == 0) (void)xb_add(&bar[XB_XCNT(b.x)], 1u);
    return b;
}
__device__ __forceinline__ void xcd_barrier_complete(unsigned* bar, unsigned x, unsigned& nloc, unsigned& nx) {
    const unsigned G = gridDim.x * gridDim.y * gridDim.z;
    unsigned sum, cnt, mine, sp = 0u;
    for (;;) {
        sum = 0u; cnt = 0u; mine = 0u;
#pragma unroll
        for (unsigned j = 0; j < 16; ++j) { const unsigned c = xb_ld(&bar[XB_XCNT(j)]); sum += c; cnt += (c > 0u) ? 1u : 0u; mine = (j == x) ? c : mine; }
        if (sum == G) break;
        __builtin_amdgcn_s_sleep(1);
        if ((++sp & 255u) == 0u) { if (xb_ld(&bar[XB_TMO])) break; if (sp > XB_SPIN_CAP) { atomicAdd(&bar[XB_TMO], 1u); break; } }
    }
    nloc = mine > 0u ? mine : 1u; nx = cnt > 0u ? cnt : 1u;
}

__device__ __forceinline__ void xcd_barrier(const XcdBarrier& b) {
    asm volatile("s_waitcnt vmcnt(0)" ::: "memory");
    __syncthreads();
    if (threadIdx.x == 0) {
        unsigned* bar = b.bar;
        __builtin_amdgcn_s_waitcnt(0);
        unsigned nloc = b.st[0], nx = b.st[1];
        if (nloc == 0u) { xcd_barrier_complete(bar, b.x, nloc, nx); b.st[0] = nloc; b.st[1] = nx; }
        const unsigned old = xb_add(&bar[XB_XSUB(b.x)], 1u);
        const unsigned gen = old / nloc;
        if (old + 1u == (gen + 1u) * nloc) {
            __builtin_amdgcn_fence(__ATOMIC_RELEASE, "agent");
            asm volatile("s_waitcnt vmcnt(0)" ::: "memory");
            const unsigned og = xb_add(&bar[XB_TOP], 1u);
            const unsigned tg = og / nx;
            if (og + 1u == (tg + 1u) * nx) xb_add(&bar[XB_TOPGEN], 1u);
            else XB_SPIN(xb_ld(&bar[XB_TOPGEN]) == tg, bar);
            __builtin_amdgcn_fence(__ATOMIC_ACQUIRE, "agent");
            xb_add(&bar[XB_XGEN(b.x)], 1u);
            asm volatile("s_waitcnt vmcnt(0)" ::: "memory");
        } else {
            XB_SPIN(xb_ld(&bar[XB_XGEN(b.x)]) == gen, bar);
            __builtin_amdgcn_fence(__ATOMIC_ACQUIRE, "agent");
            asm volatile("s_waitcnt vmcnt(0)" ::: "memory");
        }
    }
    __syncthreads();
}
__device__ __forceinline__ void transpose_item(const float* W, int ldw, int src_col0, int K, int ncols, bf16* WT, int dst_row0, LAS float* scr, int item, int lane) {
    asm volatile("" : "+v"(lane));
    const int nblk = ncols / 32, kb = item / nblk, nb = item % nblk, k0 = 64 * kb, n0 = 32 * nb;
#pragma unroll 8
    for (int i = 0; i < 32; ++i) { const int kk = 2 * i + (lane >> 5); scr[kk * 33 + (lane & 31)] = W[(size_t)(k0 + kk) * ldw + src_col0 + n0 + (lane & 31)]; }
    LDS_WAIT();
    const int c = lane & 7;
#pragma unroll
    for (int j = 0; j < 4; ++j) { const int n = (lane >> 3) + 8 * j; const LAS float* s = scr + (8 * c) * 33 + n;
        v4u o; o.x = pk2(s[0 * 33], s[1 * 33]); o.y = pk2(s[2 * 33], s[3 * 33]); o.z = pk2(s[4 * 33], s[5 * 33]); o.w = pk2(s[6 * 33], s[7 * 33]);
        *(v4u*)(WT + (size_t)(dst_row0 + n0 + n) * K + k0 + 8 * c) = o; }
    LDS_WAIT();
}

constexpr int WCV_MIX = 16 * ((1024 + 3072 + 1024 + 1024 + 32 + 32) / 32), WCV_ALL = WCV_MIX + 16 * ((1024 + 2048) / 32) + 3 * 512;
__device__ __forceinline__ void wconv_item(int it, const float* w_in, const float* wa, const float* wb, const float* wo, bf16* WT_IN, bf16* WT_A, bf16* WT_B, bf16* WT_O, LAS float* scr, int lane) {
    constexpr int c0 = 512, c1 = c0 + 1536, c2 = c1 + 512, c3 = c2 + 512, c4 = c3 + 16, c5 = c4 + 16, c6 = c5 + 512, c7 = c6 + 1024, c8 = c7 + 512, c9 = c8 + 512;
    static_assert(c5 == WCV_MIX && c9 + 512 == WCV_ALL, "weight conversion item list");
    if (it < c0) transpose_item(w_in, NIN, SRC_ZA, D, 1024, WT_IN, 0, scr, it, lane);
    else if (it < c1) transpose_item(w_in, NIN, SRC_QKVA, D, 3072, WT_IN, 1024, scr, it - c0, lane);
    else if (it < c2) transpose_item(w_in, NIN, SRC_QB, D, 1024, WT_IN, 4096, scr, it - c1, lane);
    else if (it < c3) transpose_item(w_in, NIN, SRC_VB, D, 1024, WT_IN, 5120, scr, it - c2, lane);
    else if (it < c4) transpose_item(w_in, NIN, SRC_AF, D, 32, WT_IN, 9216, scr, it - c3, lane);
    else if (it < c5) transpose_item(w_in, NIN, SRC_RF, D, 32, WT_IN, 9248, scr, it - c4, lane);
    else if (it < c6) transpose_item(w_in, NIN, SRC_GB, D, 1024, WT_IN, 6144, scr, it - c5, lane);
    else if (it < c7) transpose_item(w_in, NIN, SRC_GA, D, 2048, WT_IN, 7168, scr, it - c6, lane);
    else if (it < c8) transpose_item(wa, D, 0, D, D, WT_A, 0, scr, it - c7, lane);
    else if (it < c9) transpose_item(wb, D, 0, D, D, WT_B, 0, scr, it - c8, lane);
    else transpose_item(wo, D, 0, D, D, WT_O, 0, scr, it - c9, lane);
}
__device__ __forceinline__ void h_rows(const float* x, const float* w, bf16* h, int nrows, int gw, int ngw, int lane) {
    asm volatile("" : "+v"(lane));
    for (int m = gw; m < nrows; m += ngw) {
        const f32x4* xr = (const f32x4*)(x + (size_t)m * D) + lane; f32x4 v[4]; float s = 0.f;
#pragma unroll
        for (int j = 0; j < 4; ++j) { v[j] = xr[64 * j]; s += (v[j].x * v[j].x + v[j].y * v[j].y) + (v[j].z * v[j].z + v[j].w * v[j].w); }
        const float rstd = 1.0f / sqrtf(wave_sum(s) * (1.f / D) + EPS);
        unsigned long long* o8 = (unsigned long long*)(h + (size_t)m * D) + lane;
#pragma unroll
        for (int j = 0; j < 4; ++j) { const f32x4 ww = ((const f32x4*)w)[lane + 64 * j];
            o8[64 * j] = (unsigned long long)pkbf(v[j].x * rstd * ww.x, v[j].y * rstd * ww.y) | ((unsigned long long)pkbf(v[j].z * rstd * ww.z, v[j].w * rstd * ww.w) << 32); }
    }
}
__device__ __forceinline__ void h_rows_tiles(const float* x, const float* w, const pg8::Gemm& gt, int nrows, int gw, int ngw, int lane) {
    asm volatile("" : "+v"(lane));
    for (int m = gw; m < nrows; m += ngw) {
        const f32x4* xr = (const f32x4*)(x + (size_t)m * D) + lane; f32x4 v[4]; float s = 0.f;
#pragma unroll
        for (int j = 0; j < 4; ++j) { v[j] = xr[64 * j]; s += (v[j].x * v[j].x + v[j].y * v[j].y) + (v[j].z * v[j].z + v[j].w * v[j].w); }
        const float rstd = 1.0f / sqrtf(wave_sum(s) * (1.f / D) + EPS);
        unsigned long long* o8 = (unsigned long long*)(gt.atile(m >> 8, (size_t)256 * D * 2) + (size_t)(m & 255) * D * 2) + lane;
#pragma unroll
        for (int j = 0; j < 4; ++j) { const f32x4 ww = ((const f32x4*)w)[lane + 64 * j];
            o8[64 * j] = (unsigned long long)pkbf(v[j].x * rstd * ww.x, v[j].y * rstd * ww.y) | ((unsigned long long)pkbf(v[j].z * rstd * ww.z, v[j].w * rstd * ww.w) << 32); }
    }
}
__device__ __forceinline__ void final_rows(const float* x, const float* pre, const float* w, float* out, int nrows, int gw, int ngw, int lane) {
    asm volatile("" : "+v"(lane));
    for (int m = gw; m < nrows; m += ngw) {
        const f32x4* pr = (const f32x4*)(pre + (size_t)m * D) + lane; const f32x4* xr = (const f32x4*)(x + (size_t)m * D) + lane; f32x4 v[4]; float s = 0.f;
#pragma unroll
        for (int j = 0; j < 4; ++j) { v[j] = pr[64 * j]; s += (v[j].x * v[j].x + v[j].y * v[j].y) + (v[j].z * v[j].z + v[j].w * v[j].w); }
        const float rstd = 1.0f / sqrtf(wave_sum(s) * (1.f / D) + EPS);
        f32x4* orow = (f32x4*)(out + (size_t)m * D) + lane;
#pragma unroll
        for (int j = 0; j < 4; ++j) { const f32x4 ww = ((const f32x4*)w)[lane + 64 * j]; const f32x4 xv = xr[64 * j]; orow[64 * j] = xv + v[j] * rstd * ww; }
    }
}
__device__ __forceinline__ void small_unit(LAS unsigned char* lds, const bf16* h, const bf16* wsm, float* out, int unit) {
    int tid_l = threadIdx.x; asm volatile("" : "+v"(tid_l));
    const int tid = tid_l, lane = tid & 63, w = __builtin_amdgcn_readfirstlane(tid >> 6), r = lane & 31, hh = lane >> 5;
    const int ct = w & 1, kq = w >> 1;
    const bf16* ap = h + (size_t)(unit * 32 + r) * D + kq * 256 + 8 * hh;
    const bf16* bp = wsm + (size_t)(32 * ct + r) * D + kq * 256 + 8 * hh;
    f32x16 acc = zero16();
#pragma unroll 8
    for (int ks = 0; ks < 16; ++ks) acc = MFMA32(*(const bf16x8*)(ap + 16 * ks), *(const bf16x8*)(bp + 16 * ks), acc);
    LAS float* red = (LAS float*)lds + (size_t)w * 1024 + lane;
    if (kq != 0) {
#pragma unroll
        for (int i = 0; i < 16; ++i) red[i * 64] = acc[i]; }
    __syncthreads();
    if (kq == 0) {
        float* op = out + (size_t)(unit * 32 + 4 * hh) * 64 + 32 * ct + r;
#pragma unroll
        for (int i = 0; i < 16; ++i) op[((i & 3) + 8 * (i >> 2)) * 64] = ((acc[i] + red[2048 + i * 64]) + red[4096 + i * 64]) + red[6144 + i * 64]; }
    __syncthreads();
}

constexpr int NG = 2, MG = M / NG, NSEQG = BATCH / NG;
constexpr size_t KiB = 1024;
constexpr size_t WS_CTL = 0  , WS_WTIN = 320 * KiB, WS_WTA = WS_WTIN + 18560 * KiB, WS_WTB = WS_WTA + 2 * MiB, WS_WTO = WS_WTB + 2 * MiB, WS_SMALL = WS_WTO + 2 * MiB  ,
    WS_Z = WS_SMALL + 2 * MiB  , WS_PG = WS_Z + 16 * MiB  , WS_GBLOB = WS_PG + 80 * MiB  , WS_LBLOBB = WS_GBLOB + 98 * MiB  , WS_END = WS_LBLOBB + 32 * MiB;
static_assert(WS_END <= 256 * MiB, "workspace");
constexpr size_t WS_GATES = WS_GBLOB  , WS_M1 = WS_GATES + 64 * MiB  , WS_MERGED = WS_M1 + 32 * MiB  , WS_PRE = WS_MERGED + 32 * MiB  ;
static_assert(WS_PRE + 1 * MiB <= WS_END, "overlays");
constexpr size_t HT_TILE = 256 * 1024 * 2, WS_H0 = WS_WTIN, WS_H1 = WS_PG + (size_t)NSEQG * 4 * NCH * gla::BLOBA, WS_H2 = WS_SMALL, WS_H3 = WS_END;
constexpr int HT1 = 24, HT2 = 55, HT3 = 59;
static_assert(((size_t)NSEQG * 4 * NCH * gla::BLOBA) % HT_TILE == 0 && WS_H1 + (HT2 - HT1) * HT_TILE <= WS_PG + 3 * ((size_t)MG * 2048) && HT1 * HT_TILE <= (size_t)6144 * 2048 && (HT3 - HT2) * HT_TILE <= 2 * MiB && WS_H3 + (64 - HT3) * HT_TILE <= 256 * MiB, "h tiles");
constexpr size_t PGMAT = (size_t)MG * 1024 * 2;
static_assert((size_t)NSEQG * 4 * NCH * gla::BLOBA <= 3 * PGMAT && (size_t)NSEQG * 4 * NCH * 32768 <= PGMAT && (size_t)NSEQG * 8 * NCH * 16384 <= PGMAT, "overlays");
static_assert((size_t)NSEQG * 8 * NCH * gdn::BLOB <= 98 * MiB && (size_t)NSEQG * 4 * NCH * gla::BLOBB <= 32 * MiB, "blobs");
constexpr int LDS_BYTES = 160 * 1024, LDS_BAR = LDS_BYTES - 16;
static_assert(gla::L_END <= LDS_BAR && gdn::L_END <= LDS_BAR && gdn::C_END <= LDS_BAR && gla::CB_END <= LDS_BAR && pg8::STAGE_BYTES <= LDS_BAR, "LDS");
constexpr int N_PHASES = 12;

struct MegaArgs { const float* in[18]; float* out; unsigned char* ws; int ph_lo, ph_hi; };

__global__ void __launch_bounds__(512, 2) mega(MegaArgs a) {
    extern __shared__ __attribute__((aligned(16))) unsigned char lds_raw[];
    LAS unsigned char* lds = (LAS unsigned char*)lds_raw;
    const int tid = threadIdx.x, lane = tid & 63, wave = __builtin_amdgcn_readfirstlane(tid >> 6);
    const int G = gridDim.x, bid = blockIdx.x, gw = bid * 8 + wave, ngw = G * 8;
    unsigned char* ws = a.ws;
    const float* x = a.in[0]; const float* ln_pre_w = a.in[1]; const float* w_in = a.in[2]; const float* conv_w = a.in[3];
    if (tid < 4) ((LAS unsigned*)(lds + LDS_BAR))[tid] = 0u;
    __syncthreads();
    XcdBarrier bar = xcd_barrier_post((unsigned*)(ws + WS_CTL), (volatile LAS unsigned*)(lds + LDS_BAR));
    const int lo = a.ph_lo, hi = a.ph_hi;
#define IN(k) (lo <= (k) && (k) < hi)
#define SEAM(k) do { if (IN(k) && IN((k) + 1)) xcd_barrier(bar); } while (0)
#ifndef PROBE_REPEAT
#define PROBE_REPEAT 0
#endif
#ifndef PROBE_FLAGS
#define PROBE_FLAGS 0
#endif
#define PH(k) if (IN(k)) for (int rep_ = 0; rep_ <= ((PROBE_REPEAT >> (k)) & 1); ++rep_)
#define REPBAR() do { if (rep_) xcd_barrier(bar); } while (0)
    bf16* WT_IN = (bf16*)(ws + WS_WTIN); bf16* WT_A = (bf16*)(ws + WS_WTA); bf16* WT_B = (bf16*)(ws + WS_WTB); bf16* WT_O = (bf16*)(ws + WS_WTO);
    bf16* PG = (bf16*)(ws + WS_PG); float* SMALL = (float*)(ws + WS_SMALL);
    bf16* ORAWA = (bf16*)a.out; bf16* ORAWB = (bf16*)a.out + (size_t)M * 1024;
    pg8::Gemm gh{(const bf16*)(ws + WS_H0), WT_IN + (size_t)6144 * D, M, 3072, D, 0, (const bf16*)(ws + WS_H1), (const bf16*)(ws + WS_H2), (const bf16*)(ws + WS_H3), HT1, HT2, HT3};

    PH(0) { REPBAR();
        LAS float* scr = (LAS float*)lds + wave * (64 * 33);
        for (int it = gw; it < WCV_MIX; it += ngw) wconv_item(it, w_in, a.in[9], a.in[15], a.in[16], WT_IN, WT_A, WT_B, WT_O, scr, lane);
        h_rows(x, ln_pre_w, ORAWB + (size_t)MG * 1024, MG, gw, ngw, lane);
    }
    SEAM(0);
#ifdef PROBE_BARRIERS
    for (int i = 0; i < PROBE_BARRIERS; ++i) xcd_barrier(bar);
#endif
    for (int g = 0; g < NG; ++g) {
        const int pb = 1 + 4 * g;
        const size_t r0 = (size_t)g * MG;
        const bf16* hsrc = (g == 0 ? ORAWB : ORAWA) + (size_t)MG * 1024;
        PH(pb) { REPBAR();
            for (int u = bid; u < MG / 32; u += G) small_unit(lds, hsrc, WT_IN + (size_t)9216 * D, SMALL, u);
            pg8::Gemm gm{hsrc, WT_IN, MG, 6144, D, 0}; pg8::StaticOrder S; S.init(MG, 6144, G, bid);
            pg8::EpiBf16 E{(bf16*)(ws + WS_Z), 1024, 1024, (size_t)MG * 1024};
            pg8::gemm_phase<pg8::EpiBf16, pg8::StaticOrder, true, true>(lds, gm, S, E);
        }
        SEAM(pb);
        PH(pb + 1) { REPBAR();
            GdnPrepArgs pa{PG, PG + (size_t)MG * 1024, PG + (size_t)2 * MG * 1024, SMALL, conv_w, a.in[4], a.in[5], a.in[6], a.in[7], ws + WS_GBLOB, NSEQG, rep_ ? PROBE_FLAGS : 0};
            gdn_prep_phase(lds, pa, bid, G, ws + WS_CTL + 300 * KiB);
        }
        SEAM(pb + 1);
        PH(pb + 2) { REPBAR();
            GlaPrepArgs pa{PG + (size_t)3 * MG * 1024, PG + (size_t)4 * MG * 1024, SMALL, a.in[10], a.in[11], a.in[12], a.in[13], ws + WS_PG, ws + WS_LBLOBB, NSEQG, 0};
            gla_prep_phase(lds, pa, bid, G);
        }
        SEAM(pb + 2);
        PH(pb + 3) { REPBAR();
            constexpr int NGI = NSEQG * 8 * 2, NLI = NSEQG * 4 * 2;
            unsigned* gflag = (unsigned*)(ws + WS_CTL + 32 * KiB) + (size_t)g * (NSEQG * 8 * NCH * 8); unsigned* lflag = (unsigned*)(ws + WS_CTL + 96 * KiB) + (size_t)g * (NSEQG * 4 * NCH * 8);
            if (rep_) { gflag += 32 * 1024; lflag += 32 * 1024; }
            if (bid < NGI) { if (!(rep_ && (PROBE_FLAGS & 16))) { GdnChainArgs ca{ws + WS_GBLOB, ws + WS_PG + 4 * PGMAT, gflag, NSEQG, rep_ ? PROBE_FLAGS : 0}; gdn_chain_unit(lds, ca, bid); } }
            else if (bid < NGI + NLI) { if (!(rep_ && (PROBE_FLAGS & 32))) { GlaChainArgs ca{ws + WS_PG, ws + WS_LBLOBB, ws + WS_PG + 3 * PGMAT, lflag, NSEQG, rep_ ? PROBE_FLAGS : 0}; gla_chain_unit(lds, ca, bid - NGI); } }
            else if (!rep_) {
                const int wk = bid - NGI - NLI, nwk = G - NGI - NLI;
                if (g == 0) h_rows(x + (size_t)MG * D, ln_pre_w, ORAWA + (size_t)MG * 1024, MG, wk * 8 + wave, nwk * 8, lane);
                if (g == 0) { LAS float* scr = (LAS float*)lds + wave * (64 * 33);
                    for (int it = WCV_MIX + wk * 8 + wave; it < WCV_ALL; it += nwk * 8) wconv_item(it, w_in, a.in[9], a.in[15], a.in[16], WT_IN, WT_A, WT_B, WT_O, scr, lane);
                    __syncthreads(); }
                if (g == NG - 1) h_rows_tiles(x, ln_pre_w, gh, M, wk * 8 + wave, nwk * 8, lane);
            }
            if (!rep_) {
                constexpr int NPG = NSEQG * 8, NPL = NSEQG * 4;
                unsigned* qhead = (unsigned*)(ws + WS_CTL + 301 * KiB) + 64 * g;
                for (;;) {
                    if (tid == 0) ((LAS unsigned*)(lds + LDS_BAR))[3] = __hip_atomic_fetch_add(qhead, 1u, __ATOMIC_RELAXED, __HIP_MEMORY_SCOPE_AGENT);
                    __syncthreads();
                    const int j = (int)((LAS unsigned*)(lds + LDS_BAR))[3];
                    __syncthreads();
                    if (j >= NCH * (NPG + NPL)) break;
                    const int rk = j / (NPG + NPL), idx = j % (NPG + NPL), n = (rk & 1) ? (NCH / 2 - 1 - (rk >> 1)) : (NCH / 2 + (rk >> 1));
                    if (idx < NPG) { const int u = idx * NCH + n, hd = idx % 8, sq = idx / 8;
                        p4_unit<128, true>(lds, ws + WS_PG + 4 * PGMAT + (size_t)u * 16384, nullptr, (const bf16*)(ws + WS_Z) + ((size_t)sq * SEQ + n * CHUNK) * 1024 + hd * 128, a.in[8], ORAWA + (r0 + (size_t)sq * SEQ + n * CHUNK) * 1024 + hd * 128, gflag + (size_t)u * 8); }
                    else { const int pi = idx - NPG, u = pi * NCH + n, hd = pi % 4, sq = pi / 4;
                        p4_unit<256, false>(lds, ws + WS_PG + 3 * PGMAT + (size_t)u * 32768, ws + WS_LBLOBB + (size_t)u * gla::BLOBB + gla::B_INTRA, nullptr, a.in[14], ORAWB + (r0 + (size_t)sq * SEQ + n * CHUNK) * 1024 + hd * 256, lflag + (size_t)u * 8); }
                }
            }
        }
        SEAM(pb + 3);
    }
    PH(9) { REPBAR();
        const pg8::Gemm& gm = gh; pg8::StaticOrder S; S.init(M, 3072, G, bid);
        if (rep_ == 0) { pg8::EpiP1b E{ORAWB, (bf16*)(ws + WS_GATES), (size_t)M * 1024, ORAWB};
            pg8::gemm_phase<pg8::EpiP1b, pg8::StaticOrder, true, true>(lds, gm, S, E); }
        else { pg8::EpiP1b E{ORAWB, (bf16*)(ws + WS_GATES), (size_t)M * 1024, (bf16*)(ws + WS_MERGED)};
            pg8::gemm_phase<pg8::EpiP1b, pg8::StaticOrder, true, true>(lds, gm, S, E); }
    }
    SEAM(9);
    PH(10) { REPBAR();
        pg8::Gemm gm{ORAWA, WT_A, 2 * M, 2 * D, D, 0}; pg8::PairOrder S; S.init(M, D, G, bid);
        pg8::EpiMerge E{(bf16*)(ws + WS_M1), (bf16*)(ws + WS_MERGED), (const bf16*)(ws + WS_GATES), (size_t)M * 1024, M / 256, D / 256};
        pg8::gemm_phase<pg8::EpiMerge, pg8::PairOrder, true, true>(lds, gm, S, E);
    }
    SEAM(10);
    if (IN(11)) {
        pg8::Gemm gm{(const bf16*)(ws + WS_MERGED), WT_O, M, D, D, 0}; pg8::StaticOrder S; S.init(M, D, G, bid);
        pg8::EpiRmsRes E{x, a.in[17], a.out, (float*)(ws + WS_PRE), (unsigned*)(ws + WS_CTL + 304 * KiB)};
        pg8::gemm_phase<pg8::EpiRmsRes, pg8::StaticOrder, false, true>(lds, gm, S, E);
    }
#undef IN
#undef SEAM
}

#ifndef MK_N_LAUNCHES
#define MK_N_LAUNCHES 1
#endif
extern "C" void kernel_launch(void* const* d_in, const int* in_sizes, int n_in, void* d_out, int out_size, void* d_ws, size_t ws_size, hipStream_t stream) {
    static int ready = 0;
    if (!ready) {
        if (n_in != 18 || ws_size < 256 * MiB || out_size != M * D) { fprintf(stderr, "kernel_launch: unexpected problem shape / workspace (%d inputs, ws %zu)\n", n_in, ws_size); ready = -1; return; }
        if (hipFuncSetAttribute((const void*)mega, hipFuncAttributeMaxDynamicSharedMemorySize, LDS_BYTES) != hipSuccess) { fprintf(stderr, "kernel_launch: hipFuncSetAttribute failed\n"); ready = -1; return; }
        ready = 1;
    }
    if (ready < 0) return;
    (void)hipMemsetAsync((char*)d_ws + WS_CTL, 0, 320 * 1024, stream);
    MegaArgs a{};
    for (int i = 0; i < 18; ++i) a.in[i] = (const float*)d_in[i];
    a.out = (float*)d_out; a.ws = (unsigned char*)d_ws;
#if MK_N_LAUNCHES == 1
    a.ph_lo = 0; a.ph_hi = N_PHASES;
    hipLaunchKernelGGL(mega, dim3(256), dim3(512), LDS_BYTES, stream, a);
#else
    for (int p = 0; p < N_PHASES; ++p) { a.ph_lo = p; a.ph_hi = p + 1; hipLaunchKernelGGL(mega, dim3(256), dim3(512), LDS_BYTES, stream, a); }
#endif
}
```

Before: 960.7 us.

## Split recurrent chain workgroups into loader and compute waves, halve P4 units

Reworks several phases of the megakernel. The GDN chain now splits each workgroup so half the waves issue paced global-to-LDS DMA for upcoming chunks while the other half, at raised priority, runs the MFMA recurrence, with V, flag and state prefetches interleaved into the MFMA loop. Each chain item is split across two half-workgroups. GDN prep stores fragment blocks to the blob during the triangular solve and computes the next unit's scalars early. The P4 work queue hands two units per fetch to half-workgroups using separate LDS halves. It also adds a residency check at launch. The goal is more overlap of memory traffic with compute and better CU use, at the cost of complex synchronization and a risk of races.

Measured after the change: 872.1 us. -9.2%, faster.

```diff
diff --git a/kernel.hip b/kernel.hip
--- a/kernel.hip
+++ b/kernel.hip
@@ -394,7 +394,8 @@
         const int seg = q4 * 4 + (lane >> 4), r = seg / 3, m = seg % 3, tl = t0 - 2 + r;
         const bf16* pmat = A.pq + (size_t)m * (size_t)(A.pk - A.pq);
         const unsigned char* src = (tl >= 0 && tl < SEQ) ? (const unsigned char*)(pmat + (row0 + tl) * 1024 + h * 128) : zero_page;
-        __builtin_amdgcn_global_load_lds((const unsigned*)(src + (lane & 15) * 16), (LAS unsigned*)(lds + L_PRE + q4 * 1024), 16, 0, 0);
+        const unsigned la = (unsigned)(size_t)(lds + L_PRE + q4 * 1024);
+        asm volatile("s_mov_b32 m0, %1\n\ts_nop 0\n\tglobal_load_lds_dwordx4 %0, off" :: "v"(src + (lane & 15) * 16), "s"(la) : "memory");
     }
 }
 __device__ __forceinline__ f32x4 gdn_prep_scal(const GdnPrepArgs& A, int unit, int lane) {
@@ -402,18 +403,20 @@
     const float* sm = A.small + ((size_t)sq * SEQ + n * CHUNK + lane) * 64;
     return (f32x4){sm[h], sm[8 + h], sm[16 + h], sm[24 + h]};
 }
-__device__ __forceinline__ void gdn_prep_phase(LAS unsigned char* lds, const GdnPrepArgs& A, int bid, int G, const unsigned char* zero_page) {
+__device__ __forceinline__ void gdn_prep_block(const LAS unsigned char* lds, unsigned char* blob, int blk, int lane, int pflg) {
     using namespace gdn;
-    int tid_l = threadIdx.x; asm volatile("" : "+v"(tid_l));
-    const int tid = tid_l, lane = tid & 63, w = __builtin_amdgcn_readfirstlane(tid >> 6);
-    const int nunits = A.nseq * 8 * NCH; const int pflg = A.pad_;
-    int unit = bid;
-    f32x4 smn = (f32x4){0.f, 0.f, 0.f, 0.f};
-    if (unit < nunits) { gdn_prep_issue(lds, A, unit, w, lane, zero_page); if (w == 0) smn = gdn_prep_scal(A, unit, lane); }
-  for (; unit < nunits; unit += G) {
+    v4u f; int off;
+    if (blk < 16)      { f = frag16_rm(lds + L_KN, QS_, blk >> 2, blk & 3, lane); off = B_KA + blk * 1024; }
+    else if (blk < 32) { const int b = blk - 16; f = frag16_rm(lds + L_QN, QS_, b >> 2, b & 3, lane); off = B_QA + b * 1024; }
+    else if (blk < 48) { const int b = blk - 32; f = frag16_tr(lds + L_KN, QS_, b >> 1, b & 1, lane); off = B_KT + b * 1024; }
+    else { const int b = blk - 48, wh = b >> 3, bb = b & 7; const int lo = wh == 0 ? L_TBF : wh == 1 ? L_AF : wh == 2 ? L_TBB : L_AB;
+           f = frag16_rm(lds + lo, AS_, bb >> 1, bb & 1, lane); off = B_TBF + b * 1024; }
+    if (!(pflg & 8)) *(v4u*)(blob + off + lane * 16) = f; else asm volatile("" :: "v"(f));
+}
+__device__ __forceinline__ void gdn_prep_s1(LAS unsigned char* lds, const GdnPrepArgs& A, int unit, const f32x4 smn, int lane, int pflg) {
+    using namespace gdn;
     const int h = (unit / NCH) % 8;
     unsigned char* blob = A.blob + (size_t)unit * BLOB;
-    if (w == 0) {
         const float xf = smn.x + A.dtb_f[h], xb = smn.y + A.dtb_b[h];
         const float spf = xf > 20.f ? xf : 0.6931471805599453f * __builtin_amdgcn_logf(1.0f + __builtin_amdgcn_exp2f(1.4426950408889634f * xf));
         const float spb = xb > 20.f ? xb : 0.6931471805599453f * __builtin_amdgcn_logf(1.0f + __builtin_amdgcn_exp2f(1.4426950408889634f * xb));
@@ -431,7 +434,25 @@
         const float glf = __builtin_bit_cast(float, __builtin_amdgcn_readlane(__builtin_bit_cast(int, pf), 63)), glb = totb;
         gsc[lane] = gcf; gsc[64 + lane] = gcb; gsc[128 + lane] = __expf(gcf); gsc[192 + lane] = __expf(gcb); gsc[256 + lane] = __expf(glf - gcf); gsc[320 + lane] = __expf(glb - gcb);
         if (lane < 2) gsc[384 + lane] = __expf(lane ? glb : glf);
-    }
+}
+__device__ __forceinline__ void gdn_prep_phase(LAS unsigned char* lds, const GdnPrepArgs& A, int bid, int G, const unsigned char* zero_page) {
+    using namespace gdn;
+    int tid_l = threadIdx.x; asm volatile("" : "+v"(tid_l));
+    const int tid = tid_l, lane = tid & 63, w = __builtin_amdgcn_readfirstlane(tid >> 6);
+    const int nunits = A.nseq * 8 * NCH;
+#ifdef PROBE_PREP
+    const int pflg = A.pad_;
+#else
+    constexpr int pflg = 0;
+#endif
+    int unit = bid;
+    f32x4 smn = (f32x4){0.f, 0.f, 0.f, 0.f};
+    if (unit < nunits) { gdn_prep_issue(lds, A, unit, w, lane, zero_page); if (w == 0) smn = gdn_prep_scal(A, unit, lane); }
+    if (unit < nunits && w == 0) gdn_prep_s1(lds, A, unit, smn, lane, pflg);
+  for (; unit < nunits; unit += G) {
+    const int h = (unit / NCH) % 8;
+    unsigned char* blob = A.blob + (size_t)unit * BLOB;
+    __builtin_amdgcn_s_waitcnt(0x0F70);
     __syncthreads();
     if (!(pflg & 32)) {
         const int p0 = 8 * w;
@@ -510,6 +531,13 @@
             float p = quad_sum(p0 + p1);
             const float ti = (i == j ? 1.f : 0.f) - p;
             if (q == (i & 3)) t[i >> 2] = ti;
+            if ((i & 7) == 3 && !(pflg & 64)) {
+                constexpr int kk = 0; const int k8 = i >> 3, b = w + 8 * (k8 & 1); v4u f; int off; (void)kk;
+                if (k8 < 2)      { f = frag16_rm(lds + L_KN, QS_, b >> 2, b & 3, lane); off = B_KA + b * 1024; }
+                else if (k8 < 4) { f = frag16_rm(lds + L_QN, QS_, b >> 2, b & 3, lane); off = B_QA + b * 1024; }
+                else if (k8 < 6) { f = frag16_tr(lds + L_KN, QS_, b >> 1, b & 1, lane); off = B_KT + b * 1024; }
+                else             { f = frag16_rm(lds + (k8 == 6 ? L_AF : L_AB), AS_, w >> 1, w & 1, lane); off = (k8 == 6 ? B_AF : B_AB) + w * 1024; }
+                *(v4u*)(blob + off + lane * 16) = f; }
             __builtin_amdgcn_sched_barrier(0);
         }
 #undef SOLVE_LD
@@ -523,15 +551,10 @@
         }
     }
     LBAR();
-    if (!(pflg & 64)) for (int blk = w; blk < 80; blk += 8) {
-        v4u f; int off;
-        if (blk < 16)      { f = frag16_rm(lds + L_KN, QS_, blk >> 2, blk & 3, lane); off = B_KA + blk * 1024; }
-        else if (blk < 32) { const int b = blk - 16; f = frag16_rm(lds + L_QN, QS_, b >> 2, b & 3, lane); off = B_QA + b * 1024; }
-        else if (blk < 48) { const int b = blk - 32; f = frag16_tr(lds + L_KN, QS_, b >> 1, b & 1, lane); off = B_KT + b * 1024; }
-        else { const int b = blk - 48, wh = b >> 3, bb = b & 7; const int lo = wh == 0 ? L_TBF : wh == 1 ? L_AF : wh == 2 ? L_TBB : L_AB;
-               f = frag16_rm(lds + lo, AS_, bb >> 1, bb & 1, lane); off = B_TBF + b * 1024; }
-        if (!(pflg & 8)) *(v4u*)(blob + off + lane * 16) = f; else asm volatile("" :: "v"(f));
-    }
+    const bool has_next = unit + G < nunits;
+    if (has_next && w == 0) gdn_prep_s1(lds, A, unit + G, smn, lane, pflg);
+    if (!(pflg & 64) && !(has_next && w == 0)) for (int l = has_next ? w - 1 : w; l < 16; l += has_next ? 7 : 8)
+        gdn_prep_block(lds, blob, l < 8 ? 48 + l : 56 + l, lane, pflg);
     LBAR();
   }
 }
@@ -546,34 +569,72 @@
 #define MFMA16(a, b, c) __builtin_amdgcn_mfma_f32_16x16x32_bf16((a), (b), (c), 0, 0, 0)
 __device__ __forceinline__ bf16x8 pack16(const f32x4& a, const f32x4& b) { v4u p; p.x = pkbf(a.x, a.y); p.y = pkbf(a.z, a.w); p.z = pkbf(b.x, b.y); p.w = pkbf(b.z, b.w); return __builtin_bit_cast(bf16x8, p); }
 
-__device__ __forceinline__ void gdn_chain_unit(LAS unsigned char* lds, const GdnChainArgs& A, int item) {
+__device__ __forceinline__ void gdn_chain_unit(LAS unsigned char* lds, const GdnChainArgs& A, int item, int half) {
     using namespace gdn;
     int tid_l = threadIdx.x; asm volatile("" : "+v"(tid_l));
     const int tid = tid_l, lane = tid & 63, w = __builtin_amdgcn_readfirstlane(tid >> 6);
     const int r = lane & 15, q = lane >> 4;
-    const int c = item & 1, h = (item >> 1) & 7, sq = item >> 4; const int flags = A.flags;
+    const int cs = 4 * half + (w & 3), lw = w & 3;
+    const int c = item & 1, h = (item >> 1) & 7, sq = item >> 4;
+#ifdef MK_PROBES
+    const int flags = A.flags;
+#else
+    constexpr int flags = 0;
+#endif
     const size_t unit0 = (size_t)(sq * 8 + h) * NCH;
     const f32x4 z4 = (f32x4){0.f, 0.f, 0.f, 0.f};
     f32x4 S[8];
 #pragma unroll
     for (int t = 0; t < 8; ++t) S[t] = z4;
-    v2u vnext[4];
-    unsigned long long pwn[4]; bool have = false; unsigned fnext = 0u;
-#define GDN_ISSUE(s_, buf_) do { const int n_ = c ? NCH - 1 - (s_) : (s_); const unsigned char* bl_ = A.blob + (unit0 + n_) * BLOB; LAS unsigned char* d_ = lds + (buf_) * C_BUF; \
-        { const unsigned char* vp_ = bl_ + B_VT + (16 * w + r) * 128 + 8 * q; _Pragma("unroll") for (int i = 0; i < 4; ++i) vnext[i] = *(const v2u*)(vp_ + 32 * i); } \
-        if (!(flags & 4)) { glds_blocks_asm(d_, bl_, XBLK, w, 8, lane); \
-            if (c == 0) glds_blocks_asm(d_ + C_Y, bl_ + B_KT, YBLK, w, 8, lane); \
-            else { glds_blocks_asm(d_ + C_Y, bl_ + B_KT, 16, w, 8, lane); glds_blocks_asm(d_ + C_Y + 16384, bl_ + B_TBB, 16, w, 8, lane); } } } while (0)
-    GDN_ISSUE(0, 0);
-    __builtin_amdgcn_s_waitcnt(0x0F70);
-    __syncthreads();
+    unsigned long long vnext[4] = {0ull, 0ull, 0ull, 0ull}, pwn[4] = {0ull, 0ull, 0ull, 0ull}; bool have = false; unsigned fnext = 0u;
+    const unsigned lds0 = (unsigned)(size_t)lds;
+    const bool probe = flags != 0;
+#define DMA1(g_, l_) asm volatile("s_mov_b32 m0, %1\n\ts_nop 0\n\tglobal_load_lds_dwordx4 %0, off" :: "v"(g_), "s"(l_) : "memory")
+#define CHUNK_OF(s_) (c ? NCH - 1 - (s_) : (s_))
+#define WAITV(N_) asm volatile("s_waitcnt vmcnt(" #N_ ")" ::: "memory")
+#ifndef LOADER_PACE
+#define LOADER_PACE 2
+#endif
+    if (w >= 4) {
+        const unsigned tbo = c ? B_TBB : B_TBF;
+#define ISSUE_XG(s_) do { const unsigned char* g_ = A.blob + (unit0 + CHUNK_OF(s_)) * BLOB + lane * 16; const unsigned l_ = lds0 + ((s_) & 1) * C_BUF; \
+        _Pragma("unroll") for (int k = 0; k < 8; ++k) { const unsigned o_ = (lw + 4 * k) * 1024; DMA1(g_ + o_, l_ + o_); __builtin_amdgcn_s_sleep(LOADER_PACE); } } while (0)
+#define ISSUE_YG(s_) do { const unsigned char* g_ = A.blob + (unit0 + CHUNK_OF(s_)) * BLOB + lane * 16; const unsigned l_ = lds0 + ((s_) & 1) * C_BUF; \
+        _Pragma("unroll") for (int k = 0; k < 9; ++k) { const int b_ = lw + 4 * k; if (b_ < 34) { unsigned so_, lo_; \
+            if (b_ < 2) { so_ = B_SC + b_ * 1024; lo_ = so_; } else if (b_ < 18) { so_ = B_KT + (b_ - 2) * 1024; lo_ = C_Y + (b_ - 2) * 1024; } else { so_ = tbo + (b_ - 18) * 1024; lo_ = C_Y + 16384 + (b_ - 18) * 1024; } \
+            DMA1(g_ + so_, l_ + lo_); __builtin_amdgcn_s_sleep(LOADER_PACE); } } } while (0)
+        if (!(flags & 4)) { ISSUE_XG(0); ISSUE_YG(0); ISSUE_XG(1); }
+        WAITV(0);
+        LBAR();
+        for (int s = 0; s < NCH; ++s) {
+            if (s + 1 < NCH && !(flags & 4)) ISSUE_YG(s + 1);
+            LBAR();
+            if (s + 2 < NCH && !(flags & 4)) ISSUE_XG(s + 2);
+            if (s <= NCH - 3 && !probe) WAITV(8); else WAITV(0);
+            LBAR();
+        }
+#undef ISSUE_XG
+#undef ISSUE_YG
+        return;
+    }
+    __builtin_amdgcn_s_setprio(2);
+#define VLOAD(s_) do { const unsigned char* vp_ = A.blob + (unit0 + CHUNK_OF(s_)) * BLOB + B_VT + (16 * cs + r) * 128 + 8 * q; \
+        asm volatile("global_load_dwordx2 %0, %4, off\n\tglobal_load_dwordx2 %1, %4, off offset:32\n\tglobal_load_dwordx2 %2, %4, off offset:64\n\tglobal_load_dwordx2 %3, %4, off offset:96" \
+                     : "=&v"(vnext[0]), "=&v"(vnext[1]), "=&v"(vnext[2]), "=&v"(vnext[3]) : "v"(vp_) : "memory"); } while (0)
+    VLOAD(0);
+    WAITV(0);
+    LBAR();
+    bool prev_raised = true;
+    bf16x8 sb[4];
+#pragma unroll
+    for (int k = 0; k < 4; ++k) sb[k] = pack16(S[2 * k], S[2 * k + 1]);
     for (int s = 0; s < NCH; ++s) {
-        const int n = c ? NCH - 1 - s : s;
+        const int n = CHUNK_OF(s);
         v2u vcur[4];
 #pragma unroll
-        for (int i = 0; i < 4; ++i) vcur[i] = vnext[i];
-        unsigned long long* sp = (unsigned long long*)(A.stg + (unit0 + n) * 16384 + w * 2048) + lane;
-        unsigned* fl = A.flag + (unit0 + n) * 8 + w;
+        for (int i = 0; i < 4; ++i) vcur[i] = (v2u){(unsigned)vnext[i], (unsigned)(vnext[i] >> 32)};
+        unsigned long long* sp = (unsigned long long*)(A.stg + (unit0 + n) * 16384 + cs * 2048) + lane;
+        unsigned* fl = A.flag + (unit0 + n) * 8 + cs;
         unsigned long long pw[4];
         if (s >= NCH / 2 && !(flags & 1)) {
             if (have) {
@@ -586,23 +647,16 @@
                 __builtin_amdgcn_s_waitcnt(0x0F70);
             }
         }
-        have = false;
-        if (s + 1 >= NCH / 2 && s + 1 < NCH && !(flags & 1) && __builtin_amdgcn_readfirstlane((int)fnext) != 0) {
-            const int n1 = c ? NCH - 2 - s : s + 1; const unsigned long long* sp1 = (const unsigned long long*)(A.stg + (unit0 + n1) * 16384 + w * 2048) + lane;
-#pragma unroll
-            for (int i = 0; i < 4; ++i) pwn[i] = __hip_atomic_load(sp1 + i * 64, __ATOMIC_RELAXED, __HIP_MEMORY_SCOPE_AGENT);
-            have = true;
-        }
-        if (s + 2 >= NCH / 2 && s + 2 < NCH && !(flags & 1)) { const int n2 = c ? NCH - 3 - s : s + 2; fnext = __hip_atomic_load(A.flag + (unit0 + n2) * 8 + w, __ATOMIC_RELAXED, __HIP_MEMORY_SCOPE_AGENT); }
-        if (s + 1 < NCH) GDN_ISSUE(s + 1, (s + 1) & 1);
+        const int s1 = s + 1 < NCH ? s + 1 : s, s2 = s + 2 < NCH ? s + 2 : NCH - 1;
+        const bool have_next = s + 1 >= NCH / 2 && s + 1 < NCH && !(flags & 1) && __builtin_amdgcn_readfirstlane((int)fnext) != 0;
+        have = have_next;
         const LAS unsigned char* X = lds + (s & 1) * C_BUF; const LAS unsigned char* Y = X + C_Y; const LAS unsigned char* YT = Y + 16384;
         const LAS float* sc = (const LAS float*)(X + B_SC);
-        bf16x8 sb[4];
-#pragma unroll
-        for (int k = 0; k < 4; ++k) sb[k] = pack16(S[2 * k], S[2 * k + 1]);
         f32x4 KS[4], QS[4];
 #pragma unroll
         for (int rt = 0; rt < 4; ++rt) { KS[rt] = z4; QS[rt] = z4; }
+        bf16x8 ring2[8], ring3[8], ring4[8];
+        f32x4 vf[4]; f32x4 ev1[4], ev2[4]; float egl = 1.f;
         {
             constexpr int R = 8; bf16x8 ring[R];
 #define G1_LD(i_) lds_frag(X + (((i_) & 1) ? B_QA : B_KA), ((i_) >> 3) * 4 + (((i_) >> 1) & 3), lane)
@@ -612,33 +666,42 @@
             for (int i = 0; i < 32; ++i) { const int rt = i >> 3, ks = (i >> 1) & 3;
                 if (i & 1) QS[rt] = MFMA16(ring[i % R], sb[ks], QS[rt]); else KS[rt] = MFMA16(ring[i % R], sb[ks], KS[rt]);
                 if (i + R < 32) ring[i % R] = G1_LD(i + R);
+                if (i == 0) egl = sc[384 + c];
+                if (i >= 2 && i < 6) ev1[i - 2] = *(const LAS f32x4*)(sc + 128 + c * 64 + 16 * (i - 2) + 4 * q);
+                if (i >= 8 && i < 12) ev2[i - 8] = *(const LAS f32x4*)(sc + 256 + c * 64 + 16 * (i - 8) + 4 * q);
+                if (i >= 22 && i < 26) { const v2u vv = vcur[i - 22]; vf[i - 22] = (f32x4){bflo(vv.x), bfhi(vv.x), bflo(vv.y), bfhi(vv.y)}; }
+                if (i >= 14 && i < 22) { const int t = i - 14; S[t].x *= egl; S[t].y *= egl; S[t].z *= egl; S[t].w *= egl; }
+                if (i == 1) { const unsigned* f2 = A.flag + (unit0 + CHUNK_OF(s2)) * 8 + cs;
+                    asm volatile("global_load_dword %0, %1, off sc1" : "=&v"(fnext) : "v"(f2) : "memory"); }
+                if (i == 3 && s + 1 >= NCH / 2) { const unsigned long long* sp1 = (const unsigned long long*)(A.stg + (unit0 + CHUNK_OF(s1)) * 16384 + cs * 2048) + lane;
+                    asm volatile("global_load_dwordx2 %0, %4, off sc1\n\tglobal_load_dwordx2 %1, %4, off offset:512 sc1\n\tglobal_load_dwordx2 %2, %4, off offset:1024 sc1\n\tglobal_load_dwordx2 %3, %4, off offset:1536 sc1"
+                                 : "=&v"(pwn[0]), "=&v"(pwn[1]), "=&v"(pwn[2]), "=&v"(pwn[3]) : "v"(sp1) : "memory"); }
+                if (i == 6) VLOAD(s1);
+                if (i >= 24) ring2[i - 24] = lds_frag(YT, i - 24, lane);
                 __builtin_amdgcn_sched_barrier(0); }
 #undef G1_LD
         }
-#pragma unroll
-        for (int rt = 0; rt < 4; ++rt) { const v2u vv = vcur[rt]; const f32x4 ev = *(const LAS f32x4*)(sc + 128 + c * 64 + 16 * rt + 4 * q);
-            KS[rt].x = bflo(vv.x) - ev.x * KS[rt].x; KS[rt].y = bfhi(vv.x) - ev.y * KS[rt].y; KS[rt].z = bflo(vv.y) - ev.z * KS[rt].z; KS[rt].w = bfhi(vv.y) - ev.w * KS[rt].w; }
+        LBAR();
+#pragma unroll
+        for (int rt = 0; rt < 4; ++rt) { const f32x4 ev = ev1[rt];
+            KS[rt].x = vf[rt].x - ev.x * KS[rt].x; KS[rt].y = vf[rt].y - ev.y * KS[rt].y; KS[rt].z = vf[rt].z - ev.z * KS[rt].z; KS[rt].w = vf[rt].w - ev.w * KS[rt].w; }
         bf16x8 rb[2] = {pack16(KS[0], KS[1]), pack16(KS[2], KS[3])};
         f32x4 vn[4];
 #pragma unroll
         for (int rt = 0; rt < 4; ++rt) vn[rt] = z4;
-        {   constexpr int R = 8; bf16x8 ring[R];
-#pragma unroll
-            for (int i = 0; i < R; ++i) ring[i] = lds_frag(YT, i, lane);
-#pragma unroll
-            for (int i = 0; i < 8; ++i) { vn[i >> 1] = MFMA16(ring[i], rb[i & 1], vn[i >> 1]); __builtin_amdgcn_sched_barrier(0); }
-        }
+        f32x4 (&o)[4] = QS;
+#pragma unroll
+        for (int i = 0; i < 8; ++i) { vn[i >> 1] = MFMA16(ring2[i], rb[i & 1], vn[i >> 1]); ring3[i] = lds_frag(YT + 8192, i, lane);
+            if (i < 4) { const f32x4 ev = ev1[i]; o[i].x *= QSCALE * ev.x; o[i].y *= QSCALE * ev.y; o[i].z *= QSCALE * ev.z; o[i].w *= QSCALE * ev.w; }
+            __builtin_amdgcn_sched_barrier(0); }
         bf16x8 vb[2] = {pack16(vn[0], vn[1]), pack16(vn[2], vn[3])};
-        f32x4 (&o)[4] = QS;
-#pragma unroll
-        for (int rt = 0; rt < 4; ++rt) { const f32x4 ev = *(const LAS f32x4*)(sc + 128 + c * 64 + 16 * rt + 4 * q);
-            o[rt].x *= QSCALE * ev.x; o[rt].y *= QSCALE * ev.y; o[rt].z *= QSCALE * ev.z; o[rt].w *= QSCALE * ev.w; }
-        {   constexpr int R = 8; bf16x8 ring[R];
-#pragma unroll
-            for (int i = 0; i < R; ++i) ring[i] = lds_frag(YT + 8192, i, lane);
-#pragma unroll
-            for (int i = 0; i < 8; ++i) { o[i >> 1] = MFMA16(ring[i], vb[i & 1], o[i >> 1]); __builtin_amdgcn_sched_barrier(0); }
-        }
+        bf16x8 vb2[2];
+#pragma unroll
+        for (int i = 0; i < 8; ++i) { o[i >> 1] = MFMA16(ring3[i], vb[i & 1], o[i >> 1]); ring4[i] = lds_frag(Y, i, lane);
+            if (i < 4) { const f32x4 ev = ev2[i]; vn[i].x *= ev.x; vn[i].y *= ev.y; vn[i].z *= ev.z; vn[i].w *= ev.w; }
+            if (i == 4) vb2[0] = pack16(vn[0], vn[1]);
+            if (i == 5) vb2[1] = pack16(vn[2], vn[3]);
+            __builtin_amdgcn_sched_barrier(0); }
         if (!(flags & 1)) {
             if (s < NCH / 2) {
 #pragma unroll
@@ -650,23 +713,26 @@
             }
         }
 #pragma unroll
-        for (int rt = 0; rt < 4; ++rt) { const f32x4 ev = *(const LAS f32x4*)(sc + 256 + c * 64 + 16 * rt + 4 * q);
-            vn[rt].x *= ev.x; vn[rt].y *= ev.y; vn[rt].z *= ev.z; vn[rt].w *= ev.w; }
-        vb[0] = pack16(vn[0], vn[1]); vb[1] = pack16(vn[2], vn[3]);
-        const float egl = sc[384 + c];
-#pragma unroll
-        for (int t = 0; t < 8; ++t) { S[t].x *= egl; S[t].y *= egl; S[t].z *= egl; S[t].w *= egl; }
-        {   constexpr int R = 8; bf16x8 ring[R];
-#pragma unroll
-            for (int i = 0; i < R; ++i) ring[i] = lds_frag(Y, i, lane);
-#pragma unroll
-            for (int i = 0; i < 16; ++i) { S[i >> 1] = MFMA16(ring[i % R], vb[i & 1], S[i >> 1]); if (i + R < 16) ring[i % R] = lds_frag(Y, i + R, lane); __builtin_amdgcn_sched_barrier(0); }
-        }
-        __builtin_amdgcn_s_waitcnt(0x0F70);
-        if (!(flags & 1) && lane == 0) __hip_atomic_store(fl, s < NCH / 2 ? 1u : 2u, __ATOMIC_RELAXED, __HIP_MEMORY_SCOPE_AGENT);
-        __syncthreads();
-    }
-#undef GDN_ISSUE
+        for (int i = 0; i < 16; ++i) { S[i >> 1] = MFMA16(ring4[i % 8], vb2[i & 1], S[i >> 1]); if (i + 8 < 16) ring4[i % 8] = lds_frag(Y, i + 8, lane);
+            if (i >= 5 && (i & 3) == 1) sb[(i - 5) >> 2] = pack16(S[(i - 5) >> 1], S[((i - 5) >> 1) + 1]);
+            __builtin_amdgcn_sched_barrier(0); }
+        sb[3] = pack16(S[6], S[7]);
+        {
+            const bool drain = probe || s >= NCH - 3 || s == NCH / 2 - 1;
+            if (drain) WAITV(0); else WAITV(4);
+            if (!(flags & 1) && lane == 0) {
+                if (!prev_raised) __hip_atomic_store(A.flag + (unit0 + CHUNK_OF(s - 1)) * 8 + cs, s - 1 < NCH / 2 ? 1u : 2u, __ATOMIC_RELAXED, __HIP_MEMORY_SCOPE_AGENT);
+                if (drain) __hip_atomic_store(fl, s < NCH / 2 ? 1u : 2u, __ATOMIC_RELAXED, __HIP_MEMORY_SCOPE_AGENT);
+            }
+            prev_raised = drain;
+        }
+        LBAR();
+    }
+#undef DMA1
+#undef CHUNK_OF
+#undef VLOAD
+#undef WAITV
+    __builtin_amdgcn_s_setprio(0);
 }
 namespace gla {
 constexpr int B_QGF = 0, B_QGB = 16384, B_SC = 32768, B_KDTF = 33792, B_KDTB = 50176, BLOBA = 66560;
@@ -776,8 +842,10 @@
             const float val = (i >= j ? af[reg] : 0.f) + (i <= j ? ab[reg] : 0.f);
             *(LAS unsigned short*)(lds + L_AS + i * AS_ + j * 2) = (unsigned short)(pkbf(val, 0.f) & 0xffffu); }
     } else {
-        for (int blk = w - 4; blk < 64; blk += 4) {
-            const int wh = blk >> 4, b = blk & 15; v4u f; int off;
+        const int b0 = w - 4;
+#pragma unroll
+        for (int k = 0; k < 16; ++k) {
+            const int wh = k >> 2, b = b0 + 4 * (k & 3); v4u f; int off;
             if (wh == 0)      { f = gdn::frag_rm_perm(lds + L_QGF, QS_, b >> 3, b & 7, lane); off = B_QGF; }
             else if (wh == 1) { f = gdn::frag_rm_perm(lds + L_QGB, QS_, b >> 3, b & 7, lane); off = B_QGB; }
             else if (wh == 2) { f = frag_tr_nat(lds + L_KDF, QS_, 32 * (b >> 2), b & 3, lane); off = B_KDTF; }
@@ -816,27 +884,58 @@
     int nseq, flags;
 };
 namespace gla { constexpr int CB_Y = 17408, CB_BUF = 66560, CB_END = 2 * CB_BUF; }
-__device__ __forceinline__ void gla_chain_unit(LAS unsigned char* lds, const GlaChainArgs& A, int item) {
+__device__ __forceinline__ void gla_chain_unit(LAS unsigned char* lds, const GlaChainArgs& A, int item, int half) {
     using namespace gla;
     int tid_l = threadIdx.x; asm volatile("" : "+v"(tid_l));
     const int tid = tid_l, lane = tid & 63, w = __builtin_amdgcn_readfirstlane(tid >> 6);
     const int hh = lane >> 5;
-    const int c = item & 1, h = (item >> 1) & 3, sq = item >> 3; const int flags = A.flags;
+    const int c = item & 1, h = (item >> 1) & 3, sq = item >> 3;
+#ifdef MK_PROBES
+    const int flags = A.flags;
+#else
+    constexpr int flags = 0;
+#endif
+    const int ct = 4 * half + (w & 3), lw = w & 3;
     const size_t unit0 = (size_t)(sq * 4 + h) * NCH;
+    const unsigned lds0 = (unsigned)(size_t)lds;
+    const bool probe = flags != 0;
+#define DMA1(g_, l_) asm volatile("s_mov_b32 m0, %1\n\ts_nop 0\n\tglobal_load_lds_dwordx4 %0, off" :: "v"(g_), "s"(l_) : "memory")
+#define CHUNK_OF(s_) (c ? NCH - 1 - (s_) : (s_))
+#define WAITV(N_) asm volatile("s_waitcnt vmcnt(" #N_ ")" ::: "memory")
+    if (w >= 4) {
+        const unsigned qo = c ? B_QGB : B_QGF, ko = c ? B_KDTB : B_KDTF;
+#define ISSUE_XG(s_) do { const unsigned char* g_ = A.blobA + (unit0 + CHUNK_OF(s_)) * BLOBA + qo + lane * 16; const unsigned l_ = lds0 + ((s_) & 1) * CB_BUF; \
+        _Pragma("unroll") for (int k = 0; k < 4; ++k) { const unsigned o_ = (lw + 4 * k) * 1024; DMA1(g_ + o_, l_ + o_); } } while (0)
+#define ISSUE_YG(s_) do { const unsigned char* ga_ = A.blobA + (unit0 + CHUNK_OF(s_)) * BLOBA + lane * 16; const unsigned char* gb_ = A.blobB + (unit0 + CHUNK_OF(s_)) * BLOBB + B_VB + half * 16384 + lane * 16; \
+        const unsigned l_ = lds0 + ((s_) & 1) * CB_BUF; \
+        _Pragma("unroll") for (int k = 0; k < 9; ++k) { const int b_ = lw + 4 * k; if (b_ < 33) { \
+            if (b_ < 16) DMA1(ga_ + ko + b_ * 1024, l_ + CB_Y + b_ * 1024); else if (b_ < 32) DMA1(gb_ + (b_ - 16) * 1024, l_ + CB_Y + 16384 + (b_ - 16) * 1024); else DMA1(ga_ + B_SC, l_ + 16384); } } } while (0)
+        if (!(flags & 4)) { ISSUE_XG(0); ISSUE_YG(0); ISSUE_XG(1); }
+        WAITV(0);
+        LBAR();
+        for (int s = 0; s < NCH; ++s) {
+            if (s + 1 < NCH && !(flags & 4)) ISSUE_YG(s + 1);
+            if (s <= NCH - 2 && !probe) WAITV(12); else WAITV(0);
+            LBAR();
+            if (s + 2 < NCH && !(flags & 4)) ISSUE_XG(s + 2);
+            if (s <= NCH - 3 && !probe) WAITV(12); else WAITV(0);
+            LBAR();
+        }
+#undef ISSUE_XG
+#undef ISSUE_YG
+        return;
+    }
+    __builtin_amdgcn_s_setprio(2);
     f32x16 S[4];
 #pragma unroll
     for (int t = 0; t < 4; ++t) S[t] = zero16();
-    unsigned long long pwn[8]; bool have = false; unsigned fnext = 0u;
-#define GLA_ISSUE(s_, buf_) do { if (!(flags & 4)) { const int n_ = c ? NCH - 1 - (s_) : (s_); const unsigned char* bl_ = A.blobA + (unit0 + n_) * BLOBA; const unsigned char* bb_ = A.blobB + (unit0 + n_) * BLOBB; \
-        LAS unsigned char* d_ = lds + (buf_) * CB_BUF; glds_blocks_asm(d_, bl_ + (c ? B_QGB : B_QGF), 16, w, 8, lane); if (w == 7) glds_blocks_asm(d_ + 16384, bl_ + B_SC, 1, 0, 1, lane); \
-        glds_blocks_asm(d_ + CB_Y, bl_ + (c ? B_KDTB : B_KDTF), 16, w, 8, lane); glds_blocks_asm(d_ + CB_Y + 16384, bb_ + B_VB, 32, w, 8, lane); } } while (0)
-    GLA_ISSUE(0, 0);
-    __builtin_amdgcn_s_waitcnt(0x0F70);
-    __syncthreads();
+    unsigned long long pwn[8] = {0ull, 0ull, 0ull, 0ull, 0ull, 0ull, 0ull, 0ull}; bool have = false; unsigned fnext = 0u;
+    LBAR();
+    bool prev_raised = true;
     for (int s = 0; s < NCH; ++s) {
-        const int n = c ? NCH - 1 - s : s;
-        unsigned long long* sp = (unsigned long long*)(A.stg + (unit0 + n) * 32768) + (size_t)w * 512 + lane;
-        unsigned* fl = A.flag + (unit0 + n) * 8 + w;
+        const int n = CHUNK_OF(s);
+        unsigned long long* sp = (unsigned long long*)(A.stg + (unit0 + n) * 32768) + (size_t)ct * 512 + lane;
+        unsigned* fl = A.flag + (unit0 + n) * 8 + ct;
         unsigned long long pw[8];
         if (s >= NCH / 2 && !(flags & 1)) {
             if (have) {
@@ -849,15 +948,8 @@
                 __builtin_amdgcn_s_waitcnt(0x0F70);
             }
         }
-        have = false;
-        if (s + 1 >= NCH / 2 && s + 1 < NCH && !(flags & 1) && __builtin_amdgcn_readfirstlane((int)fnext) != 0) {
-            const int n1 = c ? NCH - 2 - s : s + 1; const unsigned long long* sp1 = (const unsigned long long*)(A.stg + (unit0 + n1) * 32768) + (size_t)w * 512 + lane;
-#pragma unroll
-            for (int i = 0; i < 8; ++i) pwn[i] = __hip_atomic_load(sp1 + i * 64, __ATOMIC_RELAXED, __HIP_MEMORY_SCOPE_AGENT);
-            have = true;
-        }
-        if (s + 2 >= NCH / 2 && s + 2 < NCH && !(flags & 1)) { const int n2 = c ? NCH - 3 - s : s + 2; fnext = __hip_atomic_load(A.flag + (unit0 + n2) * 8 + w, __ATOMIC_RELAXED, __HIP_MEMORY_SCOPE_AGENT); }
-        if (s + 1 < NCH) GLA_ISSUE(s + 1, (s + 1) & 1);
+        const int s1 = s + 1 < NCH ? s + 1 : s, s2 = s + 2 < NCH ? s + 2 : NCH - 1;
+        have = s + 1 >= NCH / 2 && s + 1 < NCH && !(flags & 1) && __builtin_amdgcn_readfirstlane((int)fnext) != 0;
         const LAS unsigned char* X = lds + (s & 1) * CB_BUF; const LAS unsigned char* Y = X + CB_Y;
         const LAS float* EG = (const LAS float*)(X + 16384) + c * 128;
         bf16x8 sb[8];
@@ -868,8 +960,16 @@
 #pragma unroll
             for (int i = 0; i < R; ++i) ring[i] = lds_frag(X, i, lane);
 #pragma unroll
-            for (int i = 0; i < 16; ++i) { o[i >> 3] = MFMA32(ring[i % R], sb[i & 7], o[i >> 3]); if (i + R < 16) ring[i % R] = lds_frag(X, i + R, lane); __builtin_amdgcn_sched_barrier(0); }
-        }
+            for (int i = 0; i < 16; ++i) { o[i >> 3] = MFMA32(ring[i % R], sb[i & 7], o[i >> 3]); if (i + R < 16) ring[i % R] = lds_frag(X, i + R, lane);
+                if (i == 1) { const unsigned* f2 = A.flag + (unit0 + CHUNK_OF(s2)) * 8 + ct;
+                    asm volatile("global_load_dword %0, %1, off sc1" : "=&v"(fnext) : "v"(f2) : "memory"); }
+                if (i == 3 && s + 1 >= NCH / 2) { const unsigned long long* sp1 = (const unsigned long long*)(A.stg + (unit0 + CHUNK_OF(s1)) * 32768) + (size_t)ct * 512 + lane;
+                    asm volatile("global_load_dwordx2 %0, %8, off sc1\n\tglobal_load_dwordx2 %1, %8, off offset:512 sc1\n\tglobal_load_dwordx2 %2, %8, off offset:1024 sc1\n\tglobal_load_dwordx2 %3, %8, off offset:1536 sc1\n\t"
+                                 "global_load_dwordx2 %4, %8, off offset:2048 sc1\n\tglobal_load_dwordx2 %5, %8, off offset:2560 sc1\n\tglobal_load_dwordx2 %6, %8, off offset:3072 sc1\n\tglobal_load_dwordx2 %7, %8, off offset:3584 sc1"
+                                 : "=&v"(pwn[0]), "=&v"(pwn[1]), "=&v"(pwn[2]), "=&v"(pwn[3]), "=&v"(pwn[4]), "=&v"(pwn[5]), "=&v"(pwn[6]), "=&v"(pwn[7]) : "v"(sp1) : "memory"); }
+                __builtin_amdgcn_sched_barrier(0); }
+        }
+        LBAR();
         if (!(flags & 1)) {
             if (s < NCH / 2) {
 #pragma unroll
@@ -887,7 +987,7 @@
         {
             bf16x8 bfr[4];
 #pragma unroll
-            for (int ks = 0; ks < 4; ++ks) bfr[ks] = lds_frag(Y + 16384, w * 4 + ks, lane);
+            for (int ks = 0; ks < 4; ++ks) bfr[ks] = lds_frag(Y + 16384, (w & 3) * 4 + ks, lane);
 #pragma unroll
             for (int t = 0; t < 4; ++t)
 #pragma unroll
@@ -899,25 +999,48 @@
 #pragma unroll
             for (int i = 0; i < 16; ++i) { S[i >> 2] = MFMA32(ring[i % R], bfr[i & 3], S[i >> 2]); if (i + R < 16) ring[i % R] = lds_frag(Y, i + R, lane); __builtin_amdgcn_sched_barrier(0); }
         }
-        __builtin_amdgcn_s_waitcnt(0x0F70);
-        if (!(flags & 1) && lane == 0) __hip_atomic_store(fl, s < NCH / 2 ? 1u : 2u, __ATOMIC_RELAXED, __HIP_MEMORY_SCOPE_AGENT);
-        __syncthreads();
-    }
-#undef GLA_ISSUE
+        {
+            const bool drain = probe || s >= NCH - 3 || s == NCH / 2 - 1;
+            if (drain) WAITV(0); else WAITV(8);
+            if (!(flags & 1) && lane == 0) {
+                if (!prev_raised) __hip_atomic_store(A.flag + (unit0 + CHUNK_OF(s - 1)) * 8 + ct, s - 1 < NCH / 2 ? 1u : 2u, __ATOMIC_RELAXED, __HIP_MEMORY_SCOPE_AGENT);
+                if (drain) __hip_atomic_store(fl, s < NCH / 2 ? 1u : 2u, __ATOMIC_RELAXED, __HIP_MEMORY_SCOPE_AGENT);
+            }
+            prev_raised = drain;
+        }
+        LBAR();
+    }
+#undef DMA1
+#undef CHUNK_OF
+#undef WAITV
+    __builtin_amdgcn_s_setprio(0);
 }
 
 template <int NC, bool S16>
-__device__ __forceinline__ void p4_unit(LAS unsigned char* lds, const unsigned char* slot, const unsigned char* intra, const bf16* zg, const float* nw, bf16* out, const unsigned* done) {
+__device__ __forceinline__ void p4_unit(LAS unsigned char* lds, const unsigned char* slot, const unsigned char* intra, const bf16* zg, const float* nw, bf16* out, const unsigned* done, bool valid) {
     int tid_l = threadIdx.x; asm volatile("" : "+v"(tid_l));
-    const int tid = tid_l, lane = tid & 63, w = __builtin_amdgcn_readfirstlane(tid >> 6), r = lane & 31, hh = lane >> 5;
+    const int tid = tid_l & 255, lane = tid & 63, w = __builtin_amdgcn_readfirstlane(tid >> 6), r = lane & 31, hh = lane >> 5;
     constexpr int ST = NC * 2 + 16, NB = (NC / 32) * 8, CPR = NC / 8;
+    constexpr int NBW = NB / 4, NIT = (64 * CPR) / 256;
+    unsigned long long ivv[NBW]; v4u zw[NIT];
+    if (valid) {
+    if (intra) {
+#pragma unroll
+        for (int k = 0; k < NBW; ++k) ivv[k] = ((const unsigned long long*)intra)[(w + 4 * k) * 64 + lane]; }
+    if (zg) {
+#pragma unroll
+        for (int it = 0; it < NIT; ++it) { const int idx = it * 256 + tid, row = idx / CPR, ch = idx % CPR; zw[it] = *(const v4u*)(zg + (size_t)row * 1024 + ch * 8); } }
     if (done) {
         for (unsigned sp_ = 0; sp_ < (1u << 22); ++sp_) { const unsigned f = lane < 8 ? __hip_atomic_load(done + lane, __ATOMIC_RELAXED, __HIP_MEMORY_SCOPE_AGENT) : 2u; if (__all(f == 2u)) break; __builtin_amdgcn_s_sleep(8); }
     }
-    for (int b = w; b < NB; b += 8) {
-        const unsigned long long v = __hip_atomic_load((const unsigned long long*)slot + b * 64 + lane, __ATOMIC_RELAXED, __HIP_MEMORY_SCOPE_AGENT);
+    unsigned long long sv[NBW];
+#pragma unroll
+    for (int k = 0; k < NBW; ++k) sv[k] = __hip_atomic_load((const unsigned long long*)slot + (w + 4 * k) * 64 + lane, __ATOMIC_RELAXED, __HIP_MEMORY_SCOPE_AGENT);
+#pragma unroll
+    for (int k = 0; k < NBW; ++k) { const int b = w + 4 * k;
+        const unsigned long long v = sv[k];
         float x0 = bflo((unsigned)v), x1 = bfhi((unsigned)v), x2 = bflo((unsigned)(v >> 32)), x3 = bfhi((unsigned)(v >> 32));
-        if (intra) { const unsigned long long iv = ((const unsigned long long*)intra)[b * 64 + lane];
+        if (intra) { const unsigned long long iv = ivv[k];
             x0 += bflo((unsigned)iv); x1 += bfhi((unsigned)iv); x2 += bflo((unsigned)(iv >> 32)); x3 += bfhi((unsigned)(iv >> 32)); }
         int row, col;
         if (S16) { row = 16 * (b & 3) + 4 * (lane >> 4); col = 16 * (b >> 2) + (lane & 15); }
@@ -927,10 +1050,12 @@
         *(LAS unsigned short*)p = (unsigned short)(a & 0xffffu); *(LAS unsigned short*)(p + ST) = (unsigned short)(a >> 16);
         *(LAS unsigned short*)(p + 2 * ST) = (unsigned short)(bq & 0xffffu); *(LAS unsigned short*)(p + 3 * ST) = (unsigned short)(bq >> 16);
     }
+    }
     __syncthreads();
-#pragma unroll
-    for (int it = 0; it < (64 * CPR) / 512; ++it) {
-        const int idx = it * 512 + tid, row = idx / CPR, ch = idx % CPR;
+    if (valid) {
+#pragma unroll
+    for (int it = 0; it < NIT; ++it) {
+        const int idx = it * 256 + tid, row = idx / CPR, ch = idx % CPR;
         const v4u xw = *(const LAS v4u*)(lds + row * ST + ch * 16);
         float x[8] = {bflo(xw.x), bfhi(xw.x), bflo(xw.y), bfhi(xw.y), bflo(xw.z), bfhi(xw.z), bflo(xw.w), bfhi(xw.w)};
         float ss = 0.f;
@@ -940,12 +1065,13 @@
         if (NC == 256) ss += __shfl_xor(ss, 16);
         const float rstd = 1.0f / sqrtf(ss * (1.0f / NC) + EPS);
         f32x4 w0 = *(const f32x4*)(nw + ch * 8), w1 = *(const f32x4*)(nw + ch * 8 + 4);
-        if (zg) { const v4u zw = *(const v4u*)(zg + (size_t)row * 1024 + ch * 8);
-            const float z[8] = {bflo(zw.x), bfhi(zw.x), bflo(zw.y), bfhi(zw.y), bflo(zw.z), bfhi(zw.z), bflo(zw.w), bfhi(zw.w)};
+        if (zg) { const v4u zq = zw[it];
+            const float z[8] = {bflo(zq.x), bfhi(zq.x), bflo(zq.y), bfhi(zq.y), bflo(zq.z), bfhi(zq.z), bflo(zq.w), bfhi(zq.w)};
             w0.x *= z[0] * __builtin_amdgcn_rcpf(1.0f + __expf(-z[0])); w0.y *= z[1] * __builtin_amdgcn_rcpf(1.0f + __expf(-z[1])); w0.z *= z[2] * __builtin_amdgcn_rcpf(1.0f + __expf(-z[2])); w0.w *= z[3] * __builtin_amdgcn_rcpf(1.0f + __expf(-z[3]));
             w1.x *= z[4] * __builtin_amdgcn_rcpf(1.0f + __expf(-z[4])); w1.y *= z[5] * __builtin_amdgcn_rcpf(1.0f + __expf(-z[5])); w1.z *= z[6] * __builtin_amdgcn_rcpf(1.0f + __expf(-z[6])); w1.w *= z[7] * __builtin_amdgcn_rcpf(1.0f + __expf(-z[7])); }
         v4u o; o.x = pkbf(x[0] * rstd * w0.x, x[1] * rstd * w0.y); o.y = pkbf(x[2] * rstd * w0.z, x[3] * rstd * w0.w); o.z = pkbf(x[4] * rstd * w1.x, x[5] * rstd * w1.y); o.w = pkbf(x[6] * rstd * w1.z, x[7] * rstd * w1.w);
         *(v4u*)(out + (size_t)row * 1024 + ch * 8) = o;
+    }
     }
     __syncthreads();
 }
@@ -1019,8 +1145,11 @@
 __device__ __forceinline__ void transpose_item(const float* W, int ldw, int src_col0, int K, int ncols, bf16* WT, int dst_row0, LAS float* scr, int item, int lane) {
     asm volatile("" : "+v"(lane));
     const int nblk = ncols / 32, kb = item / nblk, nb = item % nblk, k0 = 64 * kb, n0 = 32 * nb;
-#pragma unroll 8
-    for (int i = 0; i < 32; ++i) { const int kk = 2 * i + (lane >> 5); scr[kk * 33 + (lane & 31)] = W[(size_t)(k0 + kk) * ldw + src_col0 + n0 + (lane & 31)]; }
+    float tv[32];
+#pragma unroll
+    for (int i = 0; i < 32; ++i) { const int kk = 2 * i + (lane >> 5); tv[i] = W[(size_t)(k0 + kk) * ldw + src_col0 + n0 + (lane & 31)]; }
+#pragma unroll
+    for (int i = 0; i < 32; ++i) { const int kk = 2 * i + (lane >> 5); scr[kk * 33 + (lane & 31)] = tv[i]; }
     LDS_WAIT();
     const int c = lane & 7;
 #pragma unroll
@@ -1046,31 +1175,42 @@
     else if (it < c9) transpose_item(wb, D, 0, D, D, WT_B, 0, scr, it - c8, lane);
     else transpose_item(wo, D, 0, D, D, WT_O, 0, scr, it - c9, lane);
 }
+template <class OutRow>
+__device__ __forceinline__ void h_rows_t(const float* x, const float* w, OutRow orow, int nrows, int gw, int ngw, int lane) {
+    asm volatile("" : "+v"(lane));
+    f32x4 v[2][4], vn[2][4], ww[4];
+#pragma unroll
+    for (int j = 0; j < 4; ++j) ww[j] = ((const f32x4*)w)[(j >> 1) * 128 + 2 * lane + (j & 1)];
+#pragma unroll
+    for (int u = 0; u < 2; ++u) { const int m = gw + u * ngw; if (m < nrows) { const f32x4* xr = (const f32x4*)(x + (size_t)m * D) + 2 * lane;
+#pragma unroll
+        for (int j = 0; j < 4; ++j) v[u][j] = xr[(j >> 1) * 128 + (j & 1)]; } }
+    for (int m0 = gw; m0 < nrows; m0 += 2 * ngw) {
+#pragma unroll
+        for (int u = 0; u < 2; ++u) { const int m = m0 + (2 + u) * ngw; if (m < nrows) { const f32x4* xr = (const f32x4*)(x + (size_t)m * D) + 2 * lane;
+#pragma unroll
+            for (int j = 0; j < 4; ++j) vn[u][j] = xr[(j >> 1) * 128 + (j & 1)]; } }
+#pragma unroll
+        for (int u = 0; u < 2; ++u) { const int m = m0 + u * ngw; if (m < nrows) {
+            float s = 0.f;
+#pragma unroll
+            for (int j = 0; j < 4; ++j) s += (v[u][j].x * v[u][j].x + v[u][j].y * v[u][j].y) + (v[u][j].z * v[u][j].z + v[u][j].w * v[u][j].w);
+            const float rstd = 1.0f / sqrtf(wave_sum(s) * (1.f / D) + EPS);
+            v4u* o16 = (v4u*)orow(m) + lane;
+#pragma unroll
+            for (int jj = 0; jj < 2; ++jj) { const f32x4 a = v[u][2 * jj], b = v[u][2 * jj + 1], wa = ww[2 * jj], wb = ww[2 * jj + 1];
+                o16[64 * jj] = (v4u){pkbf(a.x * rstd * wa.x, a.y * rstd * wa.y), pkbf(a.z * rstd * wa.z, a.w * rstd * wa.w), pkbf(b.x * rstd * wb.x, b.y * rstd * wb.y), pkbf(b.z * rstd * wb.z, b.w * rstd * wb.w)}; } } }
+#pragma unroll
+        for (int u = 0; u < 2; ++u)
+#pragma unroll
+            for (int j = 0; j < 4; ++j) v[u][j] = vn[u][j];
+    }
+}
 __device__ __forceinline__ void h_rows(const float* x, const float* w, bf16* h, int nrows, int gw, int ngw, int lane) {
-    asm volatile("" : "+v"(lane));
-    for (int m = gw; m < nrows; m += ngw) {
-        const f32x4* xr = (const f32x4*)(x + (size_t)m * D) + lane; f32x4 v[4]; float s = 0.f;
-#pragma unroll
-        for (int j = 0; j < 4; ++j) { v[j] = xr[64 * j]; s += (v[j].x * v[j].x + v[j].y * v[j].y) + (v[j].z * v[j].z + v[j].w * v[j].w); }
-        const float rstd = 1.0f / sqrtf(wave_sum(s) * (1.f / D) + EPS);
-        unsigned long long* o8 = (unsigned long long*)(h + (size_t)m * D) + lane;
-#pragma unroll
-        for (int j = 0; j < 4; ++j) { const f32x4 ww = ((const f32x4*)w)[lane + 64 * j];
-            o8[64 * j] = (unsigned long long)pkbf(v[j].x * rstd * ww.x, v[j].y * rstd * ww.y) | ((unsigned long long)pkbf(v[j].z * rstd * ww.z, v[j].w * rstd * ww.w) << 32); }
-    }
+    h_rows_t(x, w, [h](int m) { return (unsigned long long*)(h + (size_t)m * D); }, nrows, gw, ngw, lane);
 }
 __device__ __forceinline__ void h_rows_tiles(const float* x, const float* w, const pg8::Gemm& gt, int nrows, int gw, int ngw, int lane) {
-    asm volatile("" : "+v"(lane));
-    for (int m = gw; m < nrows; m += ngw) {
-        const f32x4* xr = (const f32x4*)(x + (size_t)m * D) + lane; f32x4 v[4]; float s = 0.f;
-#pragma unroll
-        for (int j = 0; j < 4; ++j) { v[j] = xr[64 * j]; s += (v[j].x * v[j].x + v[j].y * v[j].y) + (v[j].z * v[j].z + v[j].w * v[j].w); }
-        const float rstd = 1.0f / sqrtf(wave_sum(s) * (1.f / D) + EPS);
-        unsigned long long* o8 = (unsigned long long*)(gt.atile(m >> 8, (size_t)256 * D * 2) + (size_t)(m & 255) * D * 2) + lane;
-#pragma unroll
-        for (int j = 0; j < 4; ++j) { const f32x4 ww = ((const f32x4*)w)[lane + 64 * j];
-            o8[64 * j] = (unsigned long long)pkbf(v[j].x * rstd * ww.x, v[j].y * rstd * ww.y) | ((unsigned long long)pkbf(v[j].z * rstd * ww.z, v[j].w * rstd * ww.w) << 32); }
-    }
+    h_rows_t(x, w, [&gt](int m) { return (unsigned long long*)(gt.atile(m >> 8, (size_t)256 * D * 2) + (size_t)(m & 255) * D * 2); }, nrows, gw, ngw, lane);
 }
 __device__ __forceinline__ void final_rows(const float* x, const float* pre, const float* w, float* out, int nrows, int gw, int ngw, int lane) {
     asm volatile("" : "+v"(lane));
@@ -1119,6 +1259,7 @@
 static_assert((size_t)NSEQG * 4 * NCH * gla::BLOBA <= 3 * PGMAT && (size_t)NSEQG * 4 * NCH * 32768 <= PGMAT && (size_t)NSEQG * 8 * NCH * 16384 <= PGMAT, "overlays");
 static_assert((size_t)NSEQG * 8 * NCH * gdn::BLOB <= 98 * MiB && (size_t)NSEQG * 4 * NCH * gla::BLOBB <= 32 * MiB, "blobs");
 constexpr int LDS_BYTES = 160 * 1024, LDS_BAR = LDS_BYTES - 16;
+static_assert(2 * 34816 <= LDS_BAR && 64 * (256 * 2 + 16) <= 34816 && (NCH * (NSEQG * 8 + NSEQG * 4)) % 2 == 0 && (NSEQG * 8) % 2 == 0, "P4 half-workgroup units");
 static_assert(gla::L_END <= LDS_BAR && gdn::L_END <= LDS_BAR && gdn::C_END <= LDS_BAR && gla::CB_END <= LDS_BAR && pg8::STAGE_BYTES <= LDS_BAR, "LDS");
 constexpr int N_PHASES = 12;
 
@@ -1181,11 +1322,11 @@
         }
         SEAM(pb + 2);
         PH(pb + 3) { REPBAR();
-            constexpr int NGI = NSEQG * 8 * 2, NLI = NSEQG * 4 * 2;
+            constexpr int NGI = NSEQG * 8 * 2 * 2, NLI = NSEQG * 4 * 2 * 2;
             unsigned* gflag = (unsigned*)(ws + WS_CTL + 32 * KiB) + (size_t)g * (NSEQG * 8 * NCH * 8); unsigned* lflag = (unsigned*)(ws + WS_CTL + 96 * KiB) + (size_t)g * (NSEQG * 4 * NCH * 8);
             if (rep_) { gflag += 32 * 1024; lflag += 32 * 1024; }
-            if (bid < NGI) { if (!(rep_ && (PROBE_FLAGS & 16))) { GdnChainArgs ca{ws + WS_GBLOB, ws + WS_PG + 4 * PGMAT, gflag, NSEQG, rep_ ? PROBE_FLAGS : 0}; gdn_chain_unit(lds, ca, bid); } }
-            else if (bid < NGI + NLI) { if (!(rep_ && (PROBE_FLAGS & 32))) { GlaChainArgs ca{ws + WS_PG, ws + WS_LBLOBB, ws + WS_PG + 3 * PGMAT, lflag, NSEQG, rep_ ? PROBE_FLAGS : 0}; gla_chain_unit(lds, ca, bid - NGI); } }
+            if (bid < NGI) { if (!(rep_ && (PROBE_FLAGS & 16))) { GdnChainArgs ca{ws + WS_GBLOB, ws + WS_PG + 4 * PGMAT, gflag, NSEQG, rep_ ? PROBE_FLAGS : 0}; gdn_chain_unit(lds, ca, (bid >> 4) * 8 + (bid & 7), (bid >> 3) & 1); } }
+            else if (bid < NGI + NLI) { if (!(rep_ && (PROBE_FLAGS & 32))) { GlaChainArgs ca{ws + WS_PG, ws + WS_LBLOBB, ws + WS_PG + 3 * PGMAT, lflag, NSEQG, rep_ ? PROBE_FLAGS : 0}; const int lb = bid - NGI; gla_chain_unit(lds, ca, (lb >> 4) * 8 + (lb & 7), (lb >> 3) & 1); } }
             else if (!rep_) {
                 const int wk = bid - NGI - NLI, nwk = G - NGI - NLI;
                 if (g == 0) h_rows(x + (size_t)MG * D, ln_pre_w, ORAWA + (size_t)MG * 1024, MG, wk * 8 + wave, nwk * 8, lane);
@@ -1197,17 +1338,20 @@
             if (!rep_) {
                 constexpr int NPG = NSEQG * 8, NPL = NSEQG * 4;
                 unsigned* qhead = (unsigned*)(ws + WS_CTL + 301 * KiB) + 64 * g;
+                const int hf = wave >> 2;
+                LAS unsigned char* lds_h = lds + hf * 34816;
                 for (;;) {
-                    if (tid == 0) ((LAS unsigned*)(lds + LDS_BAR))[3] = __hip_atomic_fetch_add(qhead, 1u, __ATOMIC_RELAXED, __HIP_MEMORY_SCOPE_AGENT);
+                    if (tid == 0) ((LAS unsigned*)(lds + LDS_BAR))[3] = __hip_atomic_fetch_add(qhead, 2u, __ATOMIC_RELAXED, __HIP_MEMORY_SCOPE_AGENT);
                     __syncthreads();
-                    const int j = (int)((LAS unsigned*)(lds + LDS_BAR))[3];
+                    const int j0 = (int)((LAS unsigned*)(lds + LDS_BAR))[3];
                     __syncthreads();
-                    if (j >= NCH * (NPG + NPL)) break;
+                    if (j0 >= NCH * (NPG + NPL)) break;
+                    const int j = j0 + hf; const bool valid = j < NCH * (NPG + NPL);
                     const int rk = j / (NPG + NPL), idx = j % (NPG + NPL), n = (rk & 1) ? (NCH / 2 - 1 - (rk >> 1)) : (NCH / 2 + (rk >> 1));
-                    if (idx < NPG) { const int u = idx * NCH + n, hd = idx % 8, sq = idx / 8;
-                        p4_unit<128, true>(lds, ws + WS_PG + 4 * PGMAT + (size_t)u * 16384, nullptr, (const bf16*)(ws + WS_Z) + ((size_t)sq * SEQ + n * CHUNK) * 1024 + hd * 128, a.in[8], ORAWA + (r0 + (size_t)sq * SEQ + n * CHUNK) * 1024 + hd * 128, gflag + (size_t)u * 8); }
+                    if ((j0 % (NPG + NPL)) < NPG) { const int u = idx * NCH + n, hd = idx % 8, sq = idx / 8;
+                        p4_unit<128, true>(lds_h, ws + WS_PG + 4 * PGMAT + (size_t)u * 16384, nullptr, (const bf16*)(ws + WS_Z) + ((size_t)sq * SEQ + n * CHUNK) * 1024 + hd * 128, a.in[8], ORAWA + (r0 + (size_t)sq * SEQ + n * CHUNK) * 1024 + hd * 128, gflag + (size_t)u * 8, valid); }
                     else { const int pi = idx - NPG, u = pi * NCH + n, hd = pi % 4, sq = pi / 4;
-                        p4_unit<256, false>(lds, ws + WS_PG + 3 * PGMAT + (size_t)u * 32768, ws + WS_LBLOBB + (size_t)u * gla::BLOBB + gla::B_INTRA, nullptr, a.in[14], ORAWB + (r0 + (size_t)sq * SEQ + n * CHUNK) * 1024 + hd * 256, lflag + (size_t)u * 8); }
+                        p4_unit<256, false>(lds_h, ws + WS_PG + 3 * PGMAT + (size_t)u * 32768, ws + WS_LBLOBB + (size_t)u * gla::BLOBB + gla::B_INTRA, nullptr, a.in[14], ORAWB + (r0 + (size_t)sq * SEQ + n * CHUNK) * 1024 + hd * 256, lflag + (size_t)u * 8, valid); }
                 }
             }
         }
@@ -1244,6 +1388,11 @@
     if (!ready) {
         if (n_in != 18 || ws_size < 256 * MiB || out_size != M * D) { fprintf(stderr, "kernel_launch: unexpected problem shape / workspace (%d inputs, ws %zu)\n", n_in, ws_size); ready = -1; return; }
         if (hipFuncSetAttribute((const void*)mega, hipFuncAttributeMaxDynamicSharedMemorySize, LDS_BYTES) != hipSuccess) { fprintf(stderr, "kernel_launch: hipFuncSetAttribute failed\n"); ready = -1; return; }
+        int dev = 0, cus = 0, per_cu = 0;
+        if (hipGetDevice(&dev) != hipSuccess || hipDeviceGetAttribute(&cus, hipDeviceAttributeMultiprocessorCount, dev) != hipSuccess) { fprintf(stderr, "kernel_launch: hipGetDevice / hipDeviceGetAttribute failed; nothing launched\n"); ready = -1; return; }
+        if (hipOccupancyMaxActiveBlocksPerMultiprocessor(&per_cu, (const void*)mega, 512, LDS_BYTES) != hipSuccess) { per_cu = 1; fprintf(stderr, "kernel_launch: note: the occupancy query failed; going ahead with one workgroup per CU (LDS budget)\n"); }
+        (void)hipGetLastError();
+        if (per_cu < 1 || (long)per_cu * cus < 256) { fprintf(stderr, "kernel_launch: the 256-workgroup grid would not be resident (%d workgroups per CU x %d CUs); nothing launched\n", per_cu, cus); ready = -1; return; }
         ready = 1;
     }
     if (ready < 0) return;
```
